# Kernel optimization log

Measured on AMD Instinct MI355X. Metric: run time of the kernel, lower is better.

## Reference

```python
"""Hybrid bidirectional encoder block (1 layer) with parallel gated token-mixer branches.

Inputs:  x (BATCH, SEQ, D_MODEL) float32 plus per-layer parameters stacked on a leading DEPTH axis.
Output:  (BATCH, SEQ, D_MODEL) = final RMSNorm of the residual stream.

Per layer:
  h = RMSNorm(x)
  one combined input projection of h -> columns partitioned into
     mixer A (grid GQA): q (8 heads), k, v (2 kv heads), SiLU gate path (1024)
     mixer B (dilated sliding-window attention): q, k, v for 3 head groups of 4 heads,
              SiLU gate path (512)
     two per-channel merge-gate logits (D_MODEL each, one per branch)
  A: per-head RMS-normalised q/k, 2-D axial rotary (row/col of a GRID_W-wide grid),
     bidirectional dense attention swept in 128-query blocks.
  B: partial rotary (theta 5e5, first quarter of head dims); each head group g uses a
     (window, dilation) pair and attends to keys at offsets 0, +-d, +-2d, ... +-window/2
     (keys gathered by stride); group outputs per head slot are combined with weights
     proportional to their softmax denominators.
  each branch output * SiLU(gate path) -> branch projection to D_MODEL
  merged = sigmoid(gA) * branchA + sigmoid(gB) * branchB -> output projection -> residual add
"""
import jax, jax.numpy as jnp
from jax import lax
import numpy as np

D_MODEL = 2048
BATCH = 4
SEQ = 2048
DEPTH = 1

HEAD_DIM = 128
GRID_W = 64
NORM_EPS = 1e-6
Q_BLOCK = 128

A_Q_HEADS = 8
A_KV_HEADS = 2
A_WIDTH = A_Q_HEADS * HEAD_DIM
A_KV_WIDTH = A_KV_HEADS * HEAD_DIM
AXIAL_THETA = 10000.0

B_PATTERNS = ((128, 1), (512, 4), (2048, 16))
B_GROUPS = len(B_PATTERNS)
B_HEADS_PER_GROUP = 4
B_WIDTH = B_HEADS_PER_GROUP * HEAD_DIM
PARTIAL_ROPE_DIM = HEAD_DIM // 4
ROPE_THETA = 500000.0

IN_SIZES = (A_WIDTH, A_KV_WIDTH, A_KV_WIDTH, A_WIDTH,
            B_GROUPS * B_WIDTH, B_GROUPS * B_WIDTH, B_GROUPS * B_WIDTH, B_WIDTH,
            D_MODEL, D_MODEL)
IN_COLS = sum(IN_SIZES)


def rms_norm(x, g):
    xf = x.astype(jnp.float32)
    y = xf * lax.rsqrt(jnp.mean(xf * xf, axis=-1, keepdims=True) + NORM_EPS)
    return (y * g.astype(jnp.float32)).astype(x.dtype)


def rope_angles(pos, dim, theta):
    expo = jnp.arange(0, dim, 2, dtype=jnp.float32) / dim
    inv_freq = 1.0 / jnp.power(jnp.asarray(theta, jnp.float32), expo)
    ang = pos.astype(jnp.float32)[:, None] * inv_freq[None, :]
    return jnp.cos(ang), jnp.sin(ang)


def apply_rotary(x, cos, sin):
    x1, x2 = jnp.split(x, 2, axis=-1)
    c = cos[None, :, None, :].astype(x.dtype)
    s = sin[None, :, None, :].astype(x.dtype)
    return jnp.concatenate([x1 * c - x2 * s, x1 * s + x2 * c], axis=-1)


def axial_rotary(x, row_id, col_id):
    half = HEAD_DIM // 2
    cr, sr = rope_angles(row_id, half, AXIAL_THETA)
    cc, sc = rope_angles(col_id, half, AXIAL_THETA)
    return jnp.concatenate([apply_rotary(x[..., :half], cr, sr),
                            apply_rotary(x[..., half:], cc, sc)], axis=-1)


def partial_rotary(x, pos):
    c, s = rope_angles(pos, PARTIAL_ROPE_DIM, ROPE_THETA)
    return jnp.concatenate([apply_rotary(x[..., :PARTIAL_ROPE_DIM], c, s),
                            x[..., PARTIAL_ROPE_DIM:]], axis=-1)


def grid_gqa_attention(q, k, v):
    B, S, Hq, D = q.shape
    G = Hq // A_KV_HEADS
    nb = S // Q_BLOCK
    scale = D ** -0.5
    qb = q.reshape(B, nb, Q_BLOCK, A_KV_HEADS, G, D).transpose(1, 0, 2, 3, 4, 5)

    def block(q_blk):
        s = jnp.einsum('bqhgd,bkhd->bhgqk', q_blk, k).astype(jnp.float32) * scale
        p = jax.nn.softmax(s, axis=-1).astype(v.dtype)
        return jnp.einsum('bhgqk,bkhd->bqhgd', p, v)

    o = lax.map(block, qb)
    return o.transpose(1, 0, 2, 3, 4, 5).reshape(B, S, Hq * D)


def dilated_band_attention(q, k, v, dilation, half):
    """Keys at offsets k*dilation, |k| <= half, around each query (self included).
    q/k/v (B,S,H,D) -> output (B,S,H,D), log-denominator (B,S,H) float32."""
    B, S, H, D = q.shape
    L = S // dilation
    C = half
    nblk = -(-L // C)
    Lp = nblk * C
    scale = D ** -0.5

    def by_stride(t):
        return t.reshape(B, L, dilation, H, D).transpose(0, 2, 1, 3, 4)

    qr, kr, vr = by_stride(q), by_stride(k), by_stride(v)
    qr = jnp.pad(qr, ((0, 0), (0, 0), (0, Lp - L), (0, 0), (0, 0)))
    kv_pad = ((0, 0), (0, 0), (C, Lp - L + C), (0, 0), (0, 0))
    kp = jnp.pad(kr, kv_pad).reshape(B, dilation, nblk + 2, C, H, D)
    vp = jnp.pad(vr, kv_pad).reshape(B, dilation, nblk + 2, C, H, D)

    def band(t):
        return jnp.concatenate([t[:, :, :-2], t[:, :, 1:-1], t[:, :, 2:]], axis=3)

    kband, vband = band(kp), band(vp)
    qb = qr.reshape(B, dilation, nblk, C, H, D)

    qi = jnp.arange(C)[:, None]
    kj = jnp.arange(3 * C)[None, :]
    rel = kj - C - qi
    kpos = jnp.arange(nblk)[:, None, None] * C + kj[None] - C
    valid = (jnp.abs(rel) <= half)[None] & (kpos >= 0) & (kpos < L)

    s = jnp.einsum('brnqhe,brnkhe->brnhqk', qb, kband).astype(jnp.float32) * scale
    s = jnp.where(valid[None, None, :, None], s, -1e30)
    m = jnp.max(s, axis=-1, keepdims=True)
    p = jnp.exp(s - m)
    l = jnp.sum(p, axis=-1)
    o = jnp.einsum('brnhqk,brnkhe->brnqhe', p.astype(v.dtype), vband)
    o = o / l.transpose(0, 1, 2, 4, 3)[..., None].astype(o.dtype)
    lse = (m[..., 0] + jnp.log(l)).transpose(0, 1, 2, 4, 3)

    o = o.reshape(B, dilation, Lp, H, D)[:, :, :L].transpose(0, 2, 1, 3, 4).reshape(B, S, H, D)
    lse = lse.reshape(B, dilation, Lp, H)[:, :, :L].transpose(0, 2, 1, 3).reshape(B, S, H)
    return o, lse


def setup_inputs(seed: int = 0) -> dict:
    key = jax.random.key(seed)
    ks = jax.random.split(key, 10)
    f32 = jnp.float32
    x = jax.random.normal(ks[0], (BATCH, SEQ, D_MODEL), f32)
    norm_gain = 1.0 + 0.02 * jax.random.normal(ks[1], (DEPTH, D_MODEL), f32)
    w_in = jax.random.normal(ks[2], (DEPTH, D_MODEL, IN_COLS), f32) * D_MODEL ** -0.5
    q_norm_gain = 1.0 + 0.02 * jax.random.normal(ks[3], (DEPTH, HEAD_DIM), f32)
    k_norm_gain = 1.0 + 0.02 * jax.random.normal(ks[4], (DEPTH, HEAD_DIM), f32)
    merge_gate_bias = 0.01 * jax.random.normal(ks[5], (DEPTH, 2, D_MODEL), f32)
    w_branch_a = jax.random.normal(ks[6], (DEPTH, A_WIDTH, D_MODEL), f32) * A_WIDTH ** -0.5
    w_branch_b = jax.random.normal(ks[7], (DEPTH, B_WIDTH, D_MODEL), f32) * B_WIDTH ** -0.5
    w_out = jax.random.normal(ks[8], (DEPTH, D_MODEL, D_MODEL), f32) * D_MODEL ** -0.5
    final_norm_gain = 1.0 + 0.02 * jax.random.normal(ks[9], (D_MODEL,), f32)
    return {"x": x, "norm_gain": norm_gain, "w_in": w_in, "q_norm_gain": q_norm_gain,
            "k_norm_gain": k_norm_gain, "merge_gate_bias": merge_gate_bias,
            "w_branch_a": w_branch_a, "w_branch_b": w_branch_b, "w_out": w_out,
            "final_norm_gain": final_norm_gain}


def reference(x, norm_gain, w_in, q_norm_gain, k_norm_gain, merge_gate_bias,
              w_branch_a, w_branch_b, w_out, final_norm_gain):
    B, S, _ = x.shape
    rows = S // GRID_W
    row_grid, col_grid = jnp.meshgrid(jnp.arange(rows, dtype=jnp.int32),
                                      jnp.arange(GRID_W, dtype=jnp.int32), indexing='ij')
    row_id, col_id = row_grid.reshape(-1), col_grid.reshape(-1)
    pos = jnp.arange(S, dtype=jnp.int32)
    split_at = [int(c) for c in np.cumsum(IN_SIZES)[:-1]]

    for l in range(DEPTH):
        h = rms_norm(x, norm_gain[l])
        proj = jnp.einsum('bsd,dc->bsc', h, w_in[l])
        qa, ka, va, ga, qb, kb, vb, gb, za, zb = jnp.split(proj, split_at, axis=-1)

        qa = axial_rotary(rms_norm(qa.reshape(B, S, A_Q_HEADS, HEAD_DIM), q_norm_gain[l]), row_id, col_id)
        ka = axial_rotary(rms_norm(ka.reshape(B, S, A_KV_HEADS, HEAD_DIM), k_norm_gain[l]), row_id, col_id)
        va = va.reshape(B, S, A_KV_HEADS, HEAD_DIM)
        ya = grid_gqa_attention(qa, ka, va) * jax.nn.silu(ga)
        pa = jnp.einsum('bsc,cd->bsd', ya, w_branch_a[l])

        nh = B_GROUPS * B_HEADS_PER_GROUP
        qb = partial_rotary(qb.reshape(B, S, nh, HEAD_DIM), pos).reshape(B, S, B_GROUPS, B_HEADS_PER_GROUP, HEAD_DIM)
        kb = partial_rotary(kb.reshape(B, S, nh, HEAD_DIM), pos).reshape(B, S, B_GROUPS, B_HEADS_PER_GROUP, HEAD_DIM)
        vb = vb.reshape(B, S, B_GROUPS, B_HEADS_PER_GROUP, HEAD_DIM)
        outs, lses = [], []
        for g, (window, dilation) in enumerate(B_PATTERNS):
            o_g, lse_g = dilated_band_attention(qb[:, :, g], kb[:, :, g], vb[:, :, g],
                                                dilation, window // (2 * dilation))
            outs.append(o_g)
            lses.append(lse_g)
        wts = jax.nn.softmax(jnp.stack(lses, axis=0), axis=0)
        ob = jnp.sum(wts[..., None].astype(x.dtype) * jnp.stack(outs, axis=0), axis=0)
        yb = ob.reshape(B, S, B_WIDTH) * jax.nn.silu(gb)
        pb = jnp.einsum('bsc,cd->bsd', yb, w_branch_b[l])

        merged = (jax.nn.sigmoid(za + merge_gate_bias[l, 0]) * pa
                  + jax.nn.sigmoid(zb + merge_gate_bias[l, 1]) * pb)
        x = x + jnp.einsum('bsd,de->bse', merged, w_out[l])

    return rms_norm(x, final_norm_gain)
```

## Files before the change

### kernel.hip

```cpp
#include <hip/hip_runtime.h>
#include <cstdio>
#include <cstdint>
#include <cmath>
__device__ __forceinline__ int fresh_lane() { int l; asm volatile("v_mbcnt_lo_u32_b32 %0, -1, 0\n\tv_mbcnt_hi_u32_b32 %0, -1, %0" : "=v"(l)); return l; }
namespace pg8 {
#define PG8_LAS __attribute__((address_space(3)))
typedef unsigned short bf16_t;
typedef short bf16x8 __attribute__((ext_vector_type(8)));
typedef float f32x4 __attribute__((ext_vector_type(4)));
typedef unsigned u32x4 __attribute__((ext_vector_type(4)));
typedef int v4i_t __attribute__((ext_vector_type(4)));
constexpr int BM = 256, BK = 64, HALF = 128, HTB = HALF * BK * 2  , STAGE_BYTES = 8 * HTB, NXCD = 8;

__host__ __device__ __forceinline__ int lds_byte(int r, int c) { const int st = (r >> 4) * 2 + (c >> 5), rr = r & 15, cc = c & 31, ob = rr * 64 + cc * 2; return st * 1024 + (ob ^ (((ob >> 9) & 1) << 5)); }
__host__ __device__ __forceinline__ void stage_rc(int b, int& R, int& C) { const int st = b / 1024, sb = b % 1024, swz = sb ^ (((sb >> 9) & 1) << 5); R = (st >> 1) * 16 + swz / 64; C = (st & 1) * 32 + (swz % 64) / 2; }
__host__ __device__ __forceinline__ int perm32(int rho) { const int n = rho >> 4, i = rho & 15; return 8 * (i >> 2) + 4 * n + (i & 3); }

struct Unit { int pm, pn; };
struct Gemm { const bf16_t* A; const bf16_t* Bt; int M, N, K; };

struct StaticOrder {
    int nM, nN, nwg, G, c, WGM;
    __host__ __device__ void init(int M, int N, int G_, int c_, int wgm = 4) { nM = M / BM; nN = N / BM; nwg = nM * nN; G = G_; c = c_; WGM = wgm; }
    __host__ __device__ bool next(int i, Unit& u) const { const long L = (long)i * G + c; if (L >= nwg) return false; unit_of((int)L, u); return true; }
    __host__ __device__ bool unit_of(int L, Unit& u) const {
        int wgid = L; { const int q = nwg / NXCD, r = nwg % NXCD, xcd = wgid % NXCD, off = wgid / NXCD; wgid = (xcd < r ? xcd * (q + 1) : r * (q + 1) + (xcd - r) * q) + off; }
        const int nig = WGM * nN, gid = wgid / nig, fm = gid * WGM, gsz = (nM - fm) < WGM ? (nM - fm) : WGM;
        u.pm = fm + ((wgid % nig) % gsz); u.pn = (wgid % nig) / gsz; return true;
    }
    __device__ __forceinline__ void a_ready(const Unit&) const {}
    __device__ __forceinline__ void done(const Unit&) const {}
};


typedef float f32x2_cv __attribute__((ext_vector_type(2))); typedef __bf16 bf16x2_cv __attribute__((ext_vector_type(2)));
__device__ __forceinline__ unsigned cvt_pk_bf16(float lo, float hi) { const f32x2_cv v = {lo, hi}; return __builtin_bit_cast(unsigned, __builtin_convertvector(v, bf16x2_cv)); }
typedef float f32x2 __attribute__((ext_vector_type(2)));

template <bool F8> struct EpiIn {
    static constexpr bool PERM = false, AFTER_DRAIN = false, FP8 = F8, INIT_ACC = false; static constexpr int HOOK_T = -1;
    bf16_t* O; int ldc; const float* cosa; const float* sina; const float* cosp; const float* sinp; const float* qg; const float* kg; const float* bias; bf16_t* SA; bf16_t* SB; PG8_LAS float* red; float eps; float sc;
    __device__ __forceinline__ static unsigned long long pk4(const f32x4 v) { return (unsigned long long)cvt_pk_bf16(v[0], v[1]) | ((unsigned long long)cvt_pk_bf16(v[2], v[3]) << 32); }
    __device__ __forceinline__ void operator()(const f32x4 (&acc)[2][2][4][2], const Unit& u, int wr, int wc, int fr_, int fq_) const {
        (void)fr_; (void)fq_; const int ln_ = fresh_lane(), fr = ln_ & 15, fq = ln_ >> 4;
        const int pn = F8 ? (u.pn < 14 ? u.pn : u.pn + 16) : u.pn + 14; const int row0 = u.pm * BM + wr * 64 + fr;
        if (pn < 5) {
#pragma unroll
            for (int ai = 0; ai < 2; ++ai)
#pragma unroll
                for (int m = 0; m < 4; ++m)
#pragma unroll
                    for (int bj = 0; bj < 2; ++bj) { const f32x4 v0 = (acc[ai][bj][m][0] * sc), v1 = (acc[ai][bj][m][1] * sc);
                        float ss = (v0[0] * v0[0] + v0[1] * v0[1]) + (v0[2] * v0[2] + v0[3] * v0[3]) + (v1[0] * v1[0] + v1[1] * v1[1]) + (v1[2] * v1[2] + v1[3] * v1[3]);
                        ss += __shfl_xor(ss, 16); ss += __shfl_xor(ss, 32);
                        if (fq == 0) red[(ai * HALF + wr * 64 + m * 16 + fr) * 8 + bj * 4 + wc] = ss; }
            asm volatile("s_waitcnt lgkmcnt(0)" ::: "memory"); __builtin_amdgcn_s_barrier(); asm volatile("" ::: "memory");
            const int half = wc >> 1, i0 = 16 * (wc & 1) + 4 * fq;
            const float* g = (pn < 4) ? qg : kg;
            const float qs = (pn < 4) ? 0.12751743082459868f : 1.f;
            const f32x4 g0 = *(const f32x4*)(g + 64 * half + i0) * qs, g1 = *(const f32x4*)(g + 64 * half + 32 + i0) * qs;
#pragma unroll
            for (int ai = 0; ai < 2; ++ai)
#pragma unroll
                for (int m = 0; m < 4; ++m) { const int row = row0 + ai * HALF + m * 16, sq = row & 2047, pos = half ? (sq & 63) : (sq >> 6);
                    const f32x4 c = *(const f32x4*)(cosa + pos * 32 + i0), sn = *(const f32x4*)(sina + pos * 32 + i0);
#pragma unroll
                    for (int bj = 0; bj < 2; ++bj) { const f32x4 pr = *(const PG8_LAS f32x4*)(red + (ai * HALF + wr * 64 + m * 16 + fr) * 8 + bj * 4);
                        const float rs = rsqrtf(((pr[0] + pr[1]) + (pr[2] + pr[3])) * (1.f / 128.f) + eps);
                        const f32x4 y0 = (acc[ai][bj][m][0] * sc) * rs * g0, y1 = (acc[ai][bj][m][1] * sc) * rs * g1;
                        const f32x4 lo = y0 * c - y1 * sn, hi = y0 * sn + y1 * c;
                        bf16_t* p = O + (size_t)row * ldc + pn * BM + bj * HALF + 64 * half + i0;
                        *(unsigned long long*)p = pk4(lo); *(unsigned long long*)(p + 32) = pk4(hi); } }
        } else if (pn >= 10 && pn < 22 && wc == 0) {
            const int i0 = 4 * fq;
#pragma unroll
            for (int ai = 0; ai < 2; ++ai)
#pragma unroll
                for (int m = 0; m < 4; ++m) { const int row = row0 + ai * HALF + m * 16, sq = row & 2047;
                    const f32x4 c = *(const f32x4*)(cosp + sq * 16 + i0), sn = *(const f32x4*)(sinp + sq * 16 + i0);
#pragma unroll
                    for (int bj = 0; bj < 2; ++bj) { const f32x4 y0 = (acc[ai][bj][m][0] * sc), y1 = (acc[ai][bj][m][1] * sc);
                        const f32x4 lo = y0 * c - y1 * sn, hi = y0 * sn + y1 * c;
                        bf16_t* p = O + (size_t)row * ldc + pn * BM + bj * HALF + i0;
                        *(unsigned long long*)p = pk4(lo); *(unsigned long long*)(p + 16) = pk4(hi); } }
        } else if (pn >= 30) {
            const int gq = pn - 30;
            const float* bs = bias + gq * HALF + wc * 32 + 8 * fq;
            const f32x4 a0 = *(const f32x4*)bs, a1 = *(const f32x4*)(bs + 4), b0 = *(const f32x4*)(bs + 2048), b1 = *(const f32x4*)(bs + 2048 + 4);
            const size_t fo = ((((size_t)(u.pm * 8 + (gq >> 1)) * 8 + (wr * 4 + wc)) * 16 + (gq & 1) * 4) * 64 + (fq * 16 + fr)) * 8;
#pragma unroll
            for (int ai = 0; ai < 2; ++ai)
#pragma unroll
                for (int m = 0; m < 4; ++m) { const f32x4 za0 = (acc[ai][0][m][0] * sc) + a0, za1 = (acc[ai][0][m][1] * sc) + a1, zb0 = (acc[ai][1][m][0] * sc) + b0, zb1 = (acc[ai][1][m][1] * sc) + b1;
                    float rr[8], ss[8];
#pragma unroll
                    for (int e = 0; e < 4; ++e) { const float ea0 = 1.f + __builtin_amdgcn_exp2f(za0[e] * -1.4426950408889634f), ea1 = 1.f + __builtin_amdgcn_exp2f(za1[e] * -1.4426950408889634f);
                        const float eb0 = 1.f + __builtin_amdgcn_exp2f(zb0[e] * -1.4426950408889634f), eb1 = 1.f + __builtin_amdgcn_exp2f(zb1[e] * -1.4426950408889634f);
                        rr[e] = eb0 * __builtin_amdgcn_rcpf(ea0); rr[4 + e] = eb1 * __builtin_amdgcn_rcpf(ea1); ss[e] = __builtin_amdgcn_rcpf(eb0); ss[4 + e] = __builtin_amdgcn_rcpf(eb1); }
                    u32x4 w; w.x = cvt_pk_bf16(rr[0], rr[1]); w.y = cvt_pk_bf16(rr[2], rr[3]); w.z = cvt_pk_bf16(rr[4], rr[5]); w.w = cvt_pk_bf16(rr[6], rr[7]);
                    __builtin_nontemporal_store(w, (u32x4*)(SA + fo + (ai * 8 + m) * 512));
                    w.x = cvt_pk_bf16(ss[0], ss[1]); w.y = cvt_pk_bf16(ss[2], ss[3]); w.z = cvt_pk_bf16(ss[4], ss[5]); w.w = cvt_pk_bf16(ss[6], ss[7]);
                    __builtin_nontemporal_store(w, (u32x4*)(SB + fo + (ai * 8 + m) * 512)); }
        } else {
            const bool act = (pn >= 6 && pn < 10) || pn == 28 || pn == 29;
            const int col0 = pn * BM + wc * 32 + 8 * fq;
#pragma unroll
            for (int ai = 0; ai < 2; ++ai)
#pragma unroll
                for (int m = 0; m < 4; ++m) { bf16_t* rowp = O + (size_t)(row0 + ai * HALF + m * 16) * ldc + col0;
#pragma unroll
                    for (int bj = 0; bj < 2; ++bj) { f32x4 v0 = (acc[ai][bj][m][0] * sc), v1 = (acc[ai][bj][m][1] * sc);
                        if (act) {
#pragma unroll
                            for (int e = 0; e < 4; ++e) { v0[e] = v0[e] * __builtin_amdgcn_rcpf(1.f + __builtin_amdgcn_exp2f(v0[e] * -1.4426950408889634f)); v1[e] = v1[e] * __builtin_amdgcn_rcpf(1.f + __builtin_amdgcn_exp2f(v1[e] * -1.4426950408889634f)); } }
                        u32x4 w; w.x = cvt_pk_bf16(v0[0], v0[1]); w.y = cvt_pk_bf16(v0[2], v0[3]); w.z = cvt_pk_bf16(v1[0], v1[1]); w.w = cvt_pk_bf16(v1[2], v1[3]);
                        *(u32x4*)(rowp + bj * HALF) = w; } }
        }
    }
};
struct EpiMerge2 {
    static constexpr bool PERM = false, AFTER_DRAIN = false, FP8 = false; static constexpr int HOOK_T = 16; static constexpr bool INIT_ACC = false;
    const bf16_t* SA; const bf16_t* SB; bf16_t* O; int ldc;
    __device__ __forceinline__ void mid(f32x4 (&acc)[2][2][4][2], const Unit& u, int wr, int wc, int fr, int fq) const {
        int lane = fq * 16 + fr; asm volatile("" : "+v"(lane));
        const size_t base = ((((size_t)(u.pm * 8 + u.pn) * 8 + (wr * 4 + wc)) * 16) * 64 + lane) * 8;
#pragma unroll
        for (int f = 0; f < 16; ++f) { const int ai = f >> 3, bj = (f >> 2) & 1, m = f & 3;
            const u32x4 a = __builtin_nontemporal_load((const u32x4*)(SA + base + f * 512));
            f32x4 r0, r1;
#pragma unroll
            for (int e = 0; e < 4; ++e) { const float q_lo = __uint_as_float(a[e] << 16), q_hi = __uint_as_float(a[e] & 0xffff0000u);
                if (e < 2) { r0[2 * e] = q_lo; r0[2 * e + 1] = q_hi; } else { r1[2 * e - 4] = q_lo; r1[2 * e - 3] = q_hi; } }
            acc[ai][bj][m][0] *= r0; acc[ai][bj][m][1] *= r1; }
    }
    __device__ __forceinline__ void operator()(const f32x4 (&acc)[2][2][4][2], const Unit& u, int wr, int wc, int fr_, int fq_) const {
        (void)fr_; (void)fq_; const int ln_ = fresh_lane(), fr = ln_ & 15, fq = ln_ >> 4;
        const int lane = fq * 16 + fr, row0 = u.pm * BM + wr * 64 + fr, col0 = u.pn * BM + wc * 32 + 8 * fq;
        const size_t base = ((((size_t)(u.pm * 8 + u.pn) * 8 + (wr * 4 + wc)) * 16) * 64 + lane) * 8;
        bf16_t* Oq = O; asm volatile("" : "+s"(Oq));
        const __amdgpu_buffer_rsrc_t rsO = __builtin_amdgcn_make_buffer_rsrc((void*)Oq, 0, 8192 * 2048 * 2, 0x00020000);
#pragma unroll
        for (int f = 0; f < 16; ++f) { const int ai = f >> 3, bj = (f >> 2) & 1, m = f & 3;
            const u32x4 b = __builtin_nontemporal_load((const u32x4*)(SB + base + f * 512));
            const f32x4 v0 = acc[ai][bj][m][0], v1 = acc[ai][bj][m][1];
            u32x4 w; w.x = cvt_pk_bf16(v0[0] * __uint_as_float(b[0] << 16), v0[1] * __uint_as_float(b[0] & 0xffff0000u)); w.y = cvt_pk_bf16(v0[2] * __uint_as_float(b[1] << 16), v0[3] * __uint_as_float(b[1] & 0xffff0000u));
            w.z = cvt_pk_bf16(v1[0] * __uint_as_float(b[2] << 16), v1[1] * __uint_as_float(b[2] & 0xffff0000u)); w.w = cvt_pk_bf16(v1[2] * __uint_as_float(b[3] << 16), v1[3] * __uint_as_float(b[3] & 0xffff0000u));
            __builtin_amdgcn_raw_buffer_store_b128(w, rsO, (int)(((size_t)(row0 + ai * HALF + m * 16) * ldc + col0 + bj * HALF) * 2), 0, 16); }
    }
};
struct EpiResidNorm {
    static constexpr bool PERM = false, AFTER_DRAIN = true, FP8 = false, INIT_ACC = true; static constexpr int HOOK_T = -1;
    const float* base; float* out; int ldc; const float* gain; float* xb; unsigned* cnt; int ntn; float eps;
    __device__ __forceinline__ void init(f32x4 (&acc)[2][2][4][2], const Unit& u, int wr, int wc, int fr, int fq) const {
        const int row0 = u.pm * BM + wr * 64 + fr, col0 = u.pn * BM + wc * 32 + 4 * fq;
#pragma unroll
        for (int ai = 0; ai < 2; ++ai)
#pragma unroll
            for (int m = 0; m < 4; ++m) { const size_t off = (size_t)(row0 + ai * HALF + m * 16) * ldc + col0;
#pragma unroll
                for (int bj = 0; bj < 2; ++bj)
#pragma unroll
                    for (int n = 0; n < 2; ++n) acc[ai][bj][m][n] = __builtin_nontemporal_load((const f32x4*)(base + off + bj * HALF + n * 16)); }
    }
    __device__ __forceinline__ void fused(f32x4 (&acc)[2][2][4][2], const Unit& u, int wr, int wc, int fr_, int fq_, PG8_LAS unsigned char* lds, int wid, int lane) const {
        (void)fr_; (void)fq_; const int ln_ = fresh_lane(), fr = ln_ & 15, fq = ln_ >> 4;
        PG8_LAS float* Pp = (PG8_LAS float*)lds;
        PG8_LAS float* Sr = (PG8_LAS float*)(lds + 4096);
        const int row0 = u.pm * BM + wr * 64 + fr, col0 = u.pn * BM + wc * 32 + 4 * fq;
#pragma unroll
        for (int ai = 0; ai < 2; ++ai)
#pragma unroll
            for (int m = 0; m < 4; ++m) { float ss = 0.f;
#pragma unroll
                for (int bj = 0; bj < 2; ++bj)
#pragma unroll
                    for (int n = 0; n < 2; ++n) { const f32x4 o = acc[ai][bj][m][n];
                        ss += (o[0] * o[0] + o[1] * o[1]) + (o[2] * o[2] + o[3] * o[3]); }
                ss += __shfl_xor(ss, 16); ss += __shfl_xor(ss, 32);
                if (fq == 0) Pp[(ai * HALF + wr * 64 + m * 16 + fr) * 4 + wc] = ss; }
        asm volatile("s_waitcnt lgkmcnt(0)" ::: "memory"); __builtin_amdgcn_s_barrier(); asm volatile("" ::: "memory");
        const int tid = wid * 64 + lane;
        if (tid < 256) { const f32x4 p = *(const PG8_LAS f32x4*)(Pp + tid * 4);
            __hip_atomic_store(xb + (size_t)(u.pm * BM + tid) * 8 + u.pn, (p[0] + p[1]) + (p[2] + p[3]), __ATOMIC_RELAXED, __HIP_MEMORY_SCOPE_AGENT); }
        asm volatile("s_waitcnt vmcnt(0)" ::: "memory"); __builtin_amdgcn_s_barrier(); asm volatile("" ::: "memory");
        if (tid == 0) __hip_atomic_fetch_add(cnt + 64 * u.pm, 1u, __ATOMIC_RELAXED, __HIP_MEMORY_SCOPE_AGENT);
        if (wid == 0) { unsigned spins = 0;
            while ((unsigned)__builtin_amdgcn_readfirstlane(__hip_atomic_load(cnt + 64 * u.pm, __ATOMIC_RELAXED, __HIP_MEMORY_SCOPE_AGENT)) < (unsigned)ntn) { __builtin_amdgcn_s_sleep(2); if (++spins > (1u << 22)) break; }
            __builtin_amdgcn_fence(__ATOMIC_ACQUIRE, "agent"); }
        asm volatile("s_waitcnt vmcnt(0) lgkmcnt(0)" ::: "memory"); __builtin_amdgcn_s_barrier(); asm volatile("" ::: "memory");
        if (tid < 256) { const float* slot = xb + (size_t)(u.pm * BM + tid) * 8; float tot = 0.f;
#pragma unroll
            for (int t = 0; t < 8; ++t) tot += __hip_atomic_load(slot + t, __ATOMIC_RELAXED, __HIP_MEMORY_SCOPE_AGENT);
            Sr[tid] = rsqrtf(tot * (1.0f / 2048.0f) + eps); }
        asm volatile("s_waitcnt lgkmcnt(0)" ::: "memory"); __builtin_amdgcn_s_barrier(); asm volatile("" ::: "memory");
#pragma unroll
        for (int bj = 0; bj < 2; ++bj)
#pragma unroll
            for (int n = 0; n < 2; ++n) { const f32x4 g = *(const f32x4*)(gain + col0 + bj * HALF + n * 16);
#pragma unroll
                for (int ai = 0; ai < 2; ++ai)
#pragma unroll
                    for (int m = 0; m < 4; ++m) { const int rl = ai * HALF + wr * 64 + m * 16 + fr; const float rs = Sr[rl];
                        __builtin_nontemporal_store(acc[ai][bj][m][n] * rs * g, (f32x4*)(out + (size_t)(u.pm * BM + rl) * ldc + col0 + bj * HALF + n * 16)); } }
    }
};

template <class Epi, class Sched, bool ALIGN_EPI = false, bool SP2 = false>
__device__ __forceinline__ void gemm_phase(PG8_LAS unsigned char* lds, const Gemm g, const Sched& S, const Epi& E, const int wave_) {
    const int wid = wave_, lane = fresh_lane(), tid = wid * 64 + lane, wr = wid >> 2, wc = wid & 3, fr = lane & 15, fq = lane >> 4;
    const int K = g.K, nt = K / BK;
    unsigned voffA[2], voffB[2];
#pragma unroll
    for (int i = 0; i < 2; ++i) { int R, C; stage_rc(tid * 16 + i * 8192, R, C); const int Rb = Epi::PERM ? ((R & ~31) + perm32(R & 31)) : R;
        voffA[i] = (unsigned)(R * K + C) * 2u; voffB[i] = (unsigned)(Rb * K + C) * 2u; }
    const unsigned kstep = (unsigned)(BK * 2);
    const unsigned hstep = (unsigned)HALF * (unsigned)K * 2u;
    const unsigned tstep = 2u * hstep;
    const __amdgpu_buffer_rsrc_t rs_voffA = __builtin_amdgcn_make_buffer_rsrc((void*)g.A, 0, (int)((unsigned)g.M * (unsigned)K * 2u), 0x00020000);
    const __amdgpu_buffer_rsrc_t rs_voffB = __builtin_amdgcn_make_buffer_rsrc((void*)g.Bt, 0, (int)((unsigned)g.N * (unsigned)K * 2u), 0x00020000);
    const unsigned ldsw = (unsigned)wid * 1024u;
    const int aoff = lds_byte(wr * 64 + fr, fq * 8), boff = lds_byte(wc * 32 + fr, fq * 8);
#define PG8_SA(b, h) (((b) * 2 + (h)) * HTB)
#define PG8_SB(b, h) ((4 + (b) * 2 + (h)) * HTB)
#define PG8_STAGE(bufoff, goff, voff) do { _Pragma("unroll") for (int _i = 0; _i < 2; ++_i) \
        __builtin_amdgcn_raw_ptr_buffer_load_lds(rs_##voff, (PG8_LAS void*)(lds + (bufoff) + ldsw + _i * 8192), 16, (int)(voff)[_i], (int)(goff), 0, 0); } while (0)
#define PG8_LDA(dst, b, h) do { _Pragma("unroll") for (int m = 0; m < 4; ++m) _Pragma("unroll") for (int k = 0; k < 2; ++k) dst[m][k] = *(const PG8_LAS bf16x8*)(lds + PG8_SA(b, h) + aoff + m * 2048 + k * 1024); } while (0)
#define PG8_LDB(dst, b, h) do { _Pragma("unroll") for (int n = 0; n < 2; ++n) _Pragma("unroll") for (int k = 0; k < 2; ++k) dst[n][k] = *(const PG8_LAS bf16x8*)(lds + PG8_SB(b, h) + boff + n * 2048 + k * 1024); } while (0)
#define PG8_CAT(x, y) __builtin_shufflevector(__builtin_bit_cast(v4i_t, x), __builtin_bit_cast(v4i_t, y), 0, 1, 2, 3, 4, 5, 6, 7)
#define PG8_MMA(ai, bj, At, Bt) do { __builtin_amdgcn_s_setprio(1); _Pragma("unroll") for (int m = 0; m < 4; ++m) _Pragma("unroll") for (int n = 0; n < 2; ++n) { \
        if constexpr (Epi::FP8) acc[ai][bj][m][n] = __builtin_amdgcn_mfma_scale_f32_16x16x128_f8f6f4(PG8_CAT(Bt[n][0], Bt[n][1]), PG8_CAT(At[m][0], At[m][1]), acc[ai][bj][m][n], 0, 0, 0, 0x7f7f7f7f, 0, 0x7f7f7f7f); \
        else { _Pragma("unroll") for (int k = 0; k < 2; ++k) acc[ai][bj][m][n] = __builtin_amdgcn_mfma_f32_16x16x32_bf16(Bt[n][k], At[m][k], acc[ai][bj][m][n], 0, 0, 0); } } \
        __builtin_amdgcn_s_setprio(0); } while (0)
#define PG8_WAIT_V(n) asm volatile("s_waitcnt vmcnt(" #n ")" ::: "memory")
#define PG8_WAIT_L(n) asm volatile("s_waitcnt lgkmcnt(" #n ")" ::: "memory")
#define PG8_BAR __builtin_amdgcn_s_barrier()
#define PG8_SCHED __builtin_amdgcn_sched_barrier(0)
    Unit cur, nxt; int ui = 0;
    if (!S.next(0, cur)) return;
    f32x4 acc[2][2][4][2];
    if constexpr (Epi::INIT_ACC) E.init(acc, cur, wr, wc, fr, fq);
    else {
#pragma unroll
    for (int a = 0; a < 2; ++a)
#pragma unroll
        for (int b = 0; b < 2; ++b)
#pragma unroll
            for (int m = 0; m < 4; ++m)
#pragma unroll
                for (int n = 0; n < 2; ++n) acc[a][b][m][n] = (f32x4){0.f, 0.f, 0.f, 0.f};
    }
    bf16x8 At[4][2], B0[2][2], B1[2][2];
    unsigned cA = (unsigned)cur.pm * tstep, cB = (unsigned)cur.pn * tstep;
    S.a_ready(cur);
    if constexpr (SP2) {
        PG8_STAGE(PG8_SB(0, 0), cB, voffB); PG8_STAGE(PG8_SB(0, 1), cB + hstep, voffB); PG8_STAGE(PG8_SA(0, 0), cA, voffA); PG8_STAGE(PG8_SA(0, 1), cA + hstep, voffA);
        if (wr == 1) PG8_BAR;
        PG8_WAIT_V(2); PG8_BAR;
        PG8_STAGE(PG8_SB(1, 0), cB + kstep, voffB); PG8_STAGE(PG8_SA(1, 0), cA + kstep, voffA); PG8_STAGE(PG8_SB(1, 1), cB + hstep + kstep, voffB);
        PG8_WAIT_V(6); PG8_BAR;
    } else {
        PG8_STAGE(PG8_SB(0, 0), cB, voffB); PG8_STAGE(PG8_SA(0, 0), cA, voffA); PG8_STAGE(PG8_SB(0, 1), cB + hstep, voffB); PG8_STAGE(PG8_SA(0, 1), cA + hstep, voffA);
        if (wr == 1) PG8_BAR;
        PG8_WAIT_V(4); PG8_BAR;
        PG8_STAGE(PG8_SB(1, 0), cB + kstep, voffB); PG8_STAGE(PG8_SA(1, 0), cA + kstep, voffA); PG8_STAGE(PG8_SB(1, 1), cB + hstep + kstep, voffB);
        PG8_WAIT_V(6); PG8_BAR;
    }
    for (;;) {
        const bool has_next = S.next(ui + 1, nxt);
        const unsigned nA = has_next ? (unsigned)nxt.pm * tstep : cA, nB = has_next ? (unsigned)nxt.pn * tstep : cB;
        for (int t = 0; t < nt; t += 2) {
            if constexpr (Epi::HOOK_T >= 0) { if (t == Epi::HOOK_T) E.mid(acc, cur, wr, wc, fr, fq); }
            const bool last = (t == nt - 2);
            const unsigned a1 = cA + (unsigned)(t + 1) * kstep;
            const unsigned a2 = last ? nA : cA + (unsigned)(t + 2) * kstep, b2 = last ? nB : cB + (unsigned)(t + 2) * kstep;
            const unsigned a3 = a2 + kstep, b3 = b2 + kstep;
            if (last && has_next) S.a_ready(nxt);
            if constexpr (SP2) {
            PG8_LDB(B0, 0, 0); PG8_LDB(B1, 0, 1); PG8_SCHED; PG8_LDA(At, 0, 0); PG8_STAGE(PG8_SA(1, 1), a1 + hstep, voffA);
            PG8_WAIT_V(8); PG8_WAIT_L(0); PG8_BAR; PG8_MMA(0, 0, At, B0); PG8_MMA(0, 1, At, B1); PG8_BAR; PG8_SCHED;
            PG8_LDA(At, 0, 1); PG8_STAGE(PG8_SB(0, 0), b2, voffB); PG8_STAGE(PG8_SB(0, 1), b2 + hstep, voffB); PG8_STAGE(PG8_SA(0, 0), a2, voffA);
            PG8_WAIT_V(8); PG8_WAIT_L(0); PG8_BAR; PG8_MMA(1, 0, At, B0); PG8_MMA(1, 1, At, B1); PG8_BAR; PG8_SCHED;
            PG8_LDB(B0, 1, 0); PG8_LDB(B1, 1, 1); PG8_SCHED; PG8_LDA(At, 1, 0); PG8_STAGE(PG8_SA(0, 1), a2 + hstep, voffA);
            PG8_WAIT_V(8); PG8_WAIT_L(0); PG8_BAR; PG8_MMA(0, 0, At, B0); PG8_MMA(0, 1, At, B1); PG8_BAR; PG8_SCHED;
            PG8_LDA(At, 1, 1); PG8_STAGE(PG8_SB(1, 0), b3, voffB); PG8_STAGE(PG8_SB(1, 1), b3 + hstep, voffB); PG8_STAGE(PG8_SA(1, 0), a3, voffA);
            PG8_WAIT_V(8); PG8_WAIT_L(0); PG8_BAR; PG8_MMA(1, 0, At, B0); PG8_MMA(1, 1, At, B1); PG8_BAR; PG8_SCHED;
            } else {
            PG8_LDB(B0, 0, 0); PG8_SCHED; PG8_LDA(At, 0, 0); PG8_STAGE(PG8_SA(1, 1), a1 + hstep, voffA);
            PG8_WAIT_L(8); PG8_BAR; PG8_WAIT_L(0); PG8_MMA(0, 0, At, B0); PG8_BAR; PG8_SCHED;
            PG8_LDB(B1, 0, 1); PG8_STAGE(PG8_SB(0, 0), b2, voffB);
            PG8_BAR; PG8_WAIT_L(0); PG8_MMA(0, 1, At, B1); PG8_BAR;
            PG8_LDA(At, 0, 1); PG8_STAGE(PG8_SA(0, 0), a2, voffA);
            PG8_BAR; PG8_WAIT_L(0); PG8_MMA(1, 0, At, B0); PG8_BAR; PG8_SCHED;
            PG8_STAGE(PG8_SB(0, 1), b2 + hstep, voffB);
            PG8_WAIT_V(6); PG8_BAR; PG8_MMA(1, 1, At, B1); PG8_BAR;
            PG8_LDB(B0, 1, 0); PG8_SCHED; PG8_LDA(At, 1, 0); PG8_STAGE(PG8_SA(0, 1), a2 + hstep, voffA);
            PG8_WAIT_L(8); PG8_BAR; PG8_WAIT_L(0); PG8_MMA(0, 0, At, B0); PG8_BAR; PG8_SCHED;
            PG8_LDB(B1, 1, 1); PG8_STAGE(PG8_SB(1, 0), b3, voffB);
            PG8_BAR; PG8_WAIT_L(0); PG8_MMA(0, 1, At, B1); PG8_BAR;
            PG8_LDA(At, 1, 1); PG8_STAGE(PG8_SA(1, 0), a3, voffA);
            PG8_BAR; PG8_WAIT_L(0); PG8_MMA(1, 0, At, B0); PG8_BAR; PG8_SCHED;
            PG8_STAGE(PG8_SB(1, 1), b3 + hstep, voffB);
            PG8_WAIT_V(6); PG8_BAR; PG8_MMA(1, 1, At, B1); PG8_BAR;
            }
        }
        if constexpr (ALIGN_EPI) { if (wr == 0) PG8_BAR; }
        if constexpr (!Epi::AFTER_DRAIN) { E(acc, cur, wr, wc, fr, fq); S.done(cur); }
        if (!has_next) break;
#pragma unroll
        for (int a = 0; a < 2; ++a)
#pragma unroll
            for (int b = 0; b < 2; ++b)
#pragma unroll
                for (int m = 0; m < 4; ++m)
#pragma unroll
                    for (int n = 0; n < 2; ++n) acc[a][b][m][n] = (f32x4){0.f, 0.f, 0.f, 0.f};
        cur = nxt; cA = nA; cB = nB; ++ui;
        if constexpr (ALIGN_EPI) { if (wr == 1) PG8_BAR; }
    }
    PG8_WAIT_V(0);
    if constexpr (!ALIGN_EPI) { if (wr == 0) PG8_BAR; }
    PG8_BAR;
    if constexpr (Epi::AFTER_DRAIN) { E.fused(acc, cur, wr, wc, fr, fq, lds, wid, lane); S.done(cur); }
#undef PG8_SA
#undef PG8_SB
#undef PG8_STAGE
#undef PG8_LDA
#undef PG8_LDB
#undef PG8_MMA
#undef PG8_CAT
#undef PG8_WAIT_V
#undef PG8_WAIT_L
#undef PG8_BAR
#undef PG8_SCHED
}
}

namespace att {
using bf16 = unsigned short;
constexpr int   D = 128, NW = 8, QBLK = 32, KVBLK = 64;
constexpr float SCALE = 0.088388347648318440f;
constexpr float THR = 8.f;
constexpr int SDEPTH = 2;
constexpr int LDQ = 7680, LDK = 7680;
constexpr int LDY = 1536;
constexpr size_t SHM_V = KVBLK * D * 2, SHM_K = KVBLK * D * 2, SHM_ATTN = 2 * SHM_V + 2 * SHM_K + NW * 64 * 4;
__device__ __forceinline__ float bf2f_(bf16 h) { return __uint_as_float(((unsigned)h) << 16); }
__device__ __forceinline__ bf16 f2bf_(float f) { unsigned u = __float_as_uint(f); return (bf16)((u + 0x7fffu + ((u >> 16) & 1u)) >> 16); }
using bf16x8 = __attribute__((ext_vector_type(8))) short;
using s16x4  = __attribute__((ext_vector_type(4))) short;
using f32x16 = __attribute__((ext_vector_type(16))) float;
using f32x8  = __attribute__((ext_vector_type(8))) float;
using u32x4  = __attribute__((ext_vector_type(4))) unsigned;
using f32x4_ = __attribute__((ext_vector_type(4))) float;
#define KSWZ(row, colB) ((row) * 256 + ((colB) ^ (((row) & 7) << 4)))
#define SBAR() __builtin_amdgcn_sched_barrier(0)
__device__ __forceinline__ int crow(int r, int hi) { return (r & 3) + 8 * (r >> 2) + 4 * hi; }
__device__ __forceinline__ unsigned cvtpk(float lo, float hi) {
  typedef float f32x2_c __attribute__((ext_vector_type(2))); typedef __bf16 bf16x2_c __attribute__((ext_vector_type(2)));
  const f32x2_c v = {lo, hi}; return __builtin_bit_cast(unsigned, __builtin_convertvector(v, bf16x2_c));
}
template <typename TIn> struct Stage;
template <> struct Stage<bf16>  { using T = bf16x8;
  __device__ static __forceinline__ T ld8(const bf16* p) { return *reinterpret_cast<const bf16x8*>(p); }
  __device__ static __forceinline__ bf16x8 tobf(T x) { return x; } };
template <> struct Stage<float> { using T = f32x8;
  __device__ static __forceinline__ T ld8(const float* p) { return *reinterpret_cast<const f32x8*>(p); }
  __device__ static __forceinline__ bf16x8 tobf(T x) {
    u32x4 w = {cvtpk(x[0], x[1]), cvtpk(x[2], x[3]), cvtpk(x[4], x[5]), cvtpk(x[6], x[7])}; return *reinterpret_cast<bf16x8*>(&w); } };

template <bool PRE = false> __device__ __forceinline__ void partialSM(f32x16& p0, f32x16& p1, float& m_reg, float& mn, float& alpha) {
  constexpr float C = PRE ? 1.f : SCALE * 1.4426950408889634f;
  float pmax = p0[0]; for (int r = 1; r < 16; ++r) pmax = fmaxf(pmax, p0[r]); for (int r = 0; r < 16; ++r) pmax = fmaxf(pmax, p1[r]);
  { auto rr = __builtin_amdgcn_permlane32_swap(__float_as_uint(pmax), __float_as_uint(pmax), false, false);
    pmax = fmaxf(__uint_as_float(rr[0]), __uint_as_float(rr[1])); }
  if (__builtin_expect(__all(pmax - m_reg <= (PRE ? THR * 1.4426950408889634f : THR / SCALE)), 1)) { mn = m_reg; alpha = 1.f; }
  else { mn = fmaxf(m_reg, pmax); alpha = __builtin_amdgcn_exp2f((m_reg - mn) * C); m_reg = mn; }
  float mnC = -mn * C;
  for (int r = 0; r < 16; ++r) p0[r] = fmaf(p0[r], C, mnC); for (int r = 0; r < 16; ++r) p1[r] = fmaf(p1[r], C, mnC);
  for (int r = 0; r < 16; ++r) p0[r] = __builtin_amdgcn_exp2f(p0[r]);
}
__device__ __forceinline__ void finishSM(f32x16& p0, f32x16& p1, float alpha, float& l_reg, bf16x8& pa0, bf16x8& pa1, bf16x8& pa2, bf16x8& pa3) {
  for (int r = 0; r < 16; ++r) p1[r] = __builtin_amdgcn_exp2f(p1[r]);
  float ps = 0; for (int r = 0; r < 16; ++r) ps += p0[r]; for (int r = 0; r < 16; ++r) ps += p1[r];
  { auto rr = __builtin_amdgcn_permlane32_swap(__float_as_uint(ps), __float_as_uint(ps), false, false);
    ps = __uint_as_float(rr[0]) + __uint_as_float(rr[1]); }
  l_reg = l_reg * alpha + ps;
#define PK4(P, BASE, OUT) do { unsigned a0 = cvtpk(P[BASE + 0], P[BASE + 1]), a1 = cvtpk(P[BASE + 2], P[BASE + 3]);   \
    unsigned b0 = cvtpk(P[BASE + 4], P[BASE + 5]), b1 = cvtpk(P[BASE + 6], P[BASE + 7]);                              \
    auto r0 = __builtin_amdgcn_permlane32_swap(a0, b0, false, false); auto r1 = __builtin_amdgcn_permlane32_swap(a1, b1, false, false); \
    u32x4 w = {r0[0], r1[0], r0[1], r1[1]}; OUT = *reinterpret_cast<bf16x8*>(&w); } while (0)
  PK4(p0, 0, pa0); PK4(p0, 8, pa1); PK4(p1, 0, pa2); PK4(p1, 8, pa3);
#undef PK4
}
__device__ __forceinline__ void half_f(f32x16& p, float& l_reg, bf16x8& o0, bf16x8& o1) {
  for (int r = 0; r < 16; ++r) p[r] = __builtin_amdgcn_exp2f(p[r]);
  float ps = 0; for (int r = 0; r < 16; ++r) ps += p[r];
  l_reg += ps;
#define PK4(P, BASE, OUT) do { unsigned a0 = cvtpk(P[BASE + 0], P[BASE + 1]), a1 = cvtpk(P[BASE + 2], P[BASE + 3]);   \
    unsigned b0 = cvtpk(P[BASE + 4], P[BASE + 5]), b1 = cvtpk(P[BASE + 6], P[BASE + 7]);                              \
    auto r0 = __builtin_amdgcn_permlane32_swap(a0, b0, false, false); auto r1 = __builtin_amdgcn_permlane32_swap(a1, b1, false, false); \
    u32x4 w = {r0[0], r1[0], r0[1], r1[1]}; OUT = *reinterpret_cast<bf16x8*>(&w); } while (0)
  PK4(p, 0, o0); PK4(p, 8, o1);
#undef PK4
}
__device__ __forceinline__ void qkt(f32x16& p0, f32x16& p1, const bf16* Ks, const bf16x8* qr, int r32, int hi) {
  p0 = f32x16{}; p1 = f32x16{};
  for (int d0 = 0; d0 < 8; ++d0) { int cb = (d0 * 16 + hi * 8) * 2;
    bf16x8 b0 = *reinterpret_cast<const bf16x8*>((const char*)Ks + KSWZ(r32, cb));
    bf16x8 b1 = *reinterpret_cast<const bf16x8*>((const char*)Ks + KSWZ(32 + r32, cb));
    p0 = __builtin_amdgcn_mfma_f32_32x32x16_bf16(b0, qr[d0], p0, 0, 0, 0);
    p1 = __builtin_amdgcn_mfma_f32_32x32x16_bf16(b1, qr[d0], p1, 0, 0, 0); }
}
__device__ __forceinline__ int v_st(int k, int c) { const int kk = (k & ~0xC) | ((k & 4) << 1) | ((k & 8) >> 1); return ((kk >> 3) * 4 + (c >> 5)) * 512 + ((kk & 7) * 32 + (c & 31)) * 2; }
__device__ __forceinline__ int v_rd_base(int lane) { return ((lane & 3) << 3) | (((lane >> 2) & 3) << 6) | (((lane >> 4) & 1) << 5) | (((lane >> 5) & 1) << 8); }
constexpr int v_rd_off(int d0, int ks, int half) { return d0 * 512 + ks * 4096 + half * 2048; }
template <int OFF> __device__ __forceinline__ s16x4 tr_read(int vb) {
  s16x4 r; asm volatile("ds_read_b64_tr_b16 %0, %1 offset:%2" : "=&v"(r) : "v"(vb), "i"(OFF) : "memory"); return r;
}
template <int D0> __device__ __forceinline__ void pv_one(f32x16& od, int vb, bf16x8 pa0, bf16x8 pa1, bf16x8 pa2, bf16x8 pa3) {
  const s16x4 l0 = tr_read<v_rd_off(D0, 0, 0)>(vb), h0 = tr_read<v_rd_off(D0, 0, 1)>(vb), l1 = tr_read<v_rd_off(D0, 1, 0)>(vb), h1 = tr_read<v_rd_off(D0, 1, 1)>(vb);
  const s16x4 l2 = tr_read<v_rd_off(D0, 2, 0)>(vb), h2 = tr_read<v_rd_off(D0, 2, 1)>(vb), l3 = tr_read<v_rd_off(D0, 3, 0)>(vb), h3 = tr_read<v_rd_off(D0, 3, 1)>(vb);
  asm volatile("s_waitcnt lgkmcnt(0)" ::: "memory"); SBAR();
#define PK(L, H) (bf16x8){L[0], L[1], L[2], L[3], H[0], H[1], H[2], H[3]}
  od = __builtin_amdgcn_mfma_f32_32x32x16_bf16(pa0, PK(l0, h0), od, 0, 0, 0);
  od = __builtin_amdgcn_mfma_f32_32x32x16_bf16(pa1, PK(l1, h1), od, 0, 0, 0);
  od = __builtin_amdgcn_mfma_f32_32x32x16_bf16(pa2, PK(l2, h2), od, 0, 0, 0);
  od = __builtin_amdgcn_mfma_f32_32x32x16_bf16(pa3, PK(l3, h3), od, 0, 0, 0);
#undef PK
}
__device__ __forceinline__ void pv_d0(f32x16* o, int vb, bf16x8 pa0, bf16x8 pa1, bf16x8 pa2, bf16x8 pa3) {
  pv_one<0>(o[0], vb, pa0, pa1, pa2, pa3); pv_one<1>(o[1], vb, pa0, pa1, pa2, pa3); pv_one<2>(o[2], vb, pa0, pa1, pa2, pa3); pv_one<3>(o[3], vb, pa0, pa1, pa2, pa3);
}

template <bool FAST> __device__ __forceinline__ void attn_dense_body(const bf16* __restrict__ Qb, const bf16* __restrict__ Kh, const bf16* __restrict__ Vh,
                                                const bf16* __restrict__ Gb, bf16* __restrict__ Yb, int seq, char* lds, const int wave_) {
  using TQ = bf16; using St = Stage<bf16>; using SQ = Stage<TQ>;
  constexpr int SDEPTH = FAST ? 2 : 2;
  const int wid = wave_, lane = fresh_lane(), tid = wid * 64 + lane, r32 = lane & 31, hi = lane >> 5;
  bf16* V_lds = (bf16*)lds; bf16* K_lds = (bf16*)(lds + 2 * SHM_V);
  float* ws = (float*)(lds + 2 * SHM_V + 2 * SHM_K) + wid * 64; float* li_l = ws; float* al_l = ws + 32;
  float m_reg = -1e30f, l_reg = 0; f32x16 o[4] = {}; bf16x8 qr[8];
  const TQ* Qw = Qb + (long)(wid * QBLK + r32) * LDQ + hi * 8;
#pragma unroll
  for (int d0 = 0; d0 < 8; ++d0) qr[d0] = SQ::tobf(SQ::ld8(Qw + d0 * 16));
  const int sr = tid >> 4, sc = (tid & 15) * 8, vst0 = v_st(sr, sc), vst1 = v_st(32 + sr, sc);
  const unsigned toff = (unsigned)(sr * LDK + sc);
  const int vb0 = (int)(uintptr_t)V_lds + v_rd_base(lane);
  struct { typename St::T vs0, vs1, ks0, ks1; } sr_[SDEPTH];
#define SLOAD(i, k0) do { const bf16* vb_ = Vh + (long)(k0) * LDK; const bf16* kb_ = Kh + (long)(k0) * LDK; \
    sr_[i].vs0 = St::ld8(vb_ + toff); sr_[i].vs1 = St::ld8(vb_ + 32 * LDK + toff); \
    sr_[i].ks0 = St::ld8(kb_ + toff); sr_[i].ks1 = St::ld8(kb_ + 32 * LDK + toff); } while (0)
#define SWRITE(b, i) do { *(bf16x8*)((char*)V_lds + (b) * SHM_V + vst0) = St::tobf(sr_[i].vs0);          \
    *(bf16x8*)((char*)V_lds + (b) * SHM_V + vst1) = St::tobf(sr_[i].vs1); int kc = sc * 2;               \
    *(bf16x8*)((char*)K_lds + (b) * SHM_K + KSWZ(sr, kc)) = St::tobf(sr_[i].ks0);                       \
    *(bf16x8*)((char*)K_lds + (b) * SHM_K + KSWZ(32 + sr, kc)) = St::tobf(sr_[i].ks1); } while (0)
#define SWAIT() do { if constexpr (SDEPTH == 2) asm volatile("s_waitcnt vmcnt(4)" ::: "memory"); else asm volatile("s_waitcnt vmcnt(0)" ::: "memory"); } while (0)
#define RESC(a) do { if (__any((a) < 1.f)) { if (hi == 0) al_l[r32] = (a); asm volatile("s_waitcnt lgkmcnt(0)" ::: "memory"); \
    for (int d = 0; d < 4; ++d) for (int r = 0; r < 16; ++r) o[d][r] *= al_l[crow(r, hi)]; } } while (0)
  f32x16 pA0, pA1, pB0, pB1; float mnA, mnB, alA, alB; bf16x8 pa0, pa1, pa2, pa3, na0, na1; const int NT = seq / KVBLK;
  constexpr int SE = 0, SO = SDEPTH - 1;
  SLOAD(SE, 0); asm volatile("s_waitcnt vmcnt(0)" ::: "memory"); SWRITE(0, SE); __syncthreads();
  qkt(pA0, pA1, K_lds, qr, r32, hi); if constexpr (FAST) half_f(pA0, l_reg, na0, na1); else partialSM<true>(pA0, pA1, m_reg, mnA, alA);
  SLOAD(SO, KVBLK); if constexpr (SDEPTH == 2) { if (2 < NT) SLOAD(SE, 2 * KVBLK); }
  SWAIT(); SWRITE(1, SO); __syncthreads();
  for (int j = 1; j + 1 < NT; j += 2) {
    SBAR(); qkt(pB0, pB1, (bf16*)((char*)K_lds + SHM_K), qr, r32, hi);
    if constexpr (FAST) { pa0 = na0; pa1 = na1; half_f(pA1, l_reg, pa2, pa3); } else finishSM(pA0, pA1, alA, l_reg, pa0, pa1, pa2, pa3); SBAR();
    SLOAD(SO, (j + SDEPTH) * KVBLK); SBAR();
    pv_d0(o, vb0, pa0, pa1, pa2, pa3); if constexpr (FAST) half_f(pB0, l_reg, na0, na1); else partialSM<true>(pB0, pB1, m_reg, mnB, alB);
    __syncthreads(); SWAIT(); SWRITE(0, SE);
    if constexpr (!FAST) RESC(alB); __syncthreads();
    SBAR(); qkt(pA0, pA1, K_lds, qr, r32, hi);
    if constexpr (FAST) { pa0 = na0; pa1 = na1; half_f(pB1, l_reg, pa2, pa3); } else finishSM(pB0, pB1, alB, l_reg, pa0, pa1, pa2, pa3); SBAR();
    if (SDEPTH == 1 || j + 3 < NT) SLOAD(SE, (j + 1 + SDEPTH) * KVBLK); SBAR();
    pv_d0(o, vb0 + (int)SHM_V, pa0, pa1, pa2, pa3); if constexpr (FAST) half_f(pA0, l_reg, na0, na1); else partialSM<true>(pA0, pA1, m_reg, mnA, alA);
    __syncthreads(); SWAIT(); SWRITE(1, SO);
    if constexpr (!FAST) RESC(alA); __syncthreads();
  }
  SBAR(); qkt(pB0, pB1, (bf16*)((char*)K_lds + SHM_K), qr, r32, hi);
  if constexpr (FAST) { pa0 = na0; pa1 = na1; half_f(pA1, l_reg, pa2, pa3); } else finishSM(pA0, pA1, alA, l_reg, pa0, pa1, pa2, pa3); SBAR();
  pv_d0(o, vb0, pa0, pa1, pa2, pa3); if constexpr (FAST) half_f(pB0, l_reg, na0, na1); else partialSM<true>(pB0, pB1, m_reg, mnB, alB);
  __syncthreads(); if constexpr (!FAST) RESC(alB);
  if constexpr (FAST) { pa0 = na0; pa1 = na1; half_f(pB1, l_reg, pa2, pa3); } else finishSM(pB0, pB1, alB, l_reg, pa0, pa1, pa2, pa3); SBAR();
  pv_d0(o, vb0 + (int)SHM_V, pa0, pa1, pa2, pa3);
  if constexpr (FAST) { auto rr = __builtin_amdgcn_permlane32_swap(__float_as_uint(l_reg), __float_as_uint(l_reg), false, false); l_reg = __uint_as_float(rr[0]) + __uint_as_float(rr[1]); }
  if (hi == 0) li_l[r32] = l_reg; asm volatile("s_waitcnt lgkmcnt(0)" ::: "memory");
  float rli[16];
#pragma unroll
  for (int r = 0; r < 16; ++r) rli[r] = __builtin_amdgcn_rcpf(li_l[crow(r, hi)]);
  __syncthreads();
  { float* stg = (float*)(lds + wid * 16384);
#pragma unroll
    for (int r = 0; r < 16; ++r) { const int orow = crow(r, hi);
#pragma unroll
      for (int d0 = 0; d0 < 4; ++d0) stg[orow * 128 + d0 * 32 + r32] = o[d0][r] * rli[r]; }
    asm volatile("s_waitcnt lgkmcnt(0)" ::: "memory");
    const int ch = lane & 15, rb = lane >> 4;
    const bf16* Gw = Gb + (long)(wid * QBLK + rb) * LDQ + ch * 8; const int yoff = ((wid * QBLK + rb) * LDY + ch * 8) * 2;
    bf16* Yq = Yb; asm volatile("" : "+s"(Yq));
    const __amdgpu_buffer_rsrc_t rsY = __builtin_amdgcn_make_buffer_rsrc((void*)Yq, 0, 0x40000000, 0x00020000);
    u32x4 gq[8];
#pragma unroll
    for (int i = 0; i < 8; ++i) gq[i] = *(const u32x4*)(Gw + (long)(4 * i) * LDQ);
#pragma unroll
    for (int i = 0; i < 8; ++i) { const float* sp = stg + (4 * i + rb) * 128 + ch * 8;
      const f32x4_ a = *(const f32x4_*)sp, b = *(const f32x4_*)(sp + 4); u32x4 w;
      w[0] = cvtpk(a[0] * __uint_as_float(gq[i][0] << 16), a[1] * __uint_as_float(gq[i][0] & 0xffff0000u));
      w[1] = cvtpk(a[2] * __uint_as_float(gq[i][1] << 16), a[3] * __uint_as_float(gq[i][1] & 0xffff0000u));
      w[2] = cvtpk(b[0] * __uint_as_float(gq[i][2] << 16), b[1] * __uint_as_float(gq[i][2] & 0xffff0000u));
      w[3] = cvtpk(b[2] * __uint_as_float(gq[i][3] << 16), b[3] * __uint_as_float(gq[i][3] & 0xffff0000u));
      __builtin_amdgcn_raw_buffer_store_b128(w, rsY, yoff + (4 * i) * LDY * 2, 0, 16); } }
  __syncthreads();
#undef SLOAD
#undef SWRITE
#undef SWAIT
#undef RESC
}

__device__ __forceinline__ void attn_band_unit(const bf16* __restrict__ P, bf16* __restrict__ OG, float* __restrict__ LSE, int g, int b, int h, int blk, int cqb, int ckb, int cvb, int seqlen, int ntok, char* lds, const int wave_) {
  using St = Stage<bf16>;
  const int wid = wave_, lane = fresh_lane(), tid = wid * 64 + lane, r32 = lane & 31, hi = lane >> 5;
  bf16* V_lds = (bf16*)lds; bf16* K_lds = (bf16*)(lds + 2 * SHM_V);
  float* ws = (float*)(lds + 2 * SHM_V + 2 * SHM_K) + wid * 64; float* li_l = ws; float* al_l = ws + 32;
  const int dil = (g == 0) ? 1 : (g == 1 ? 4 : 16), head = g * 4 + h;
  int rq, lq0, ntile, t_lo, res0;
  if (g < 2) { const int kb = (g == 0) ? blk : (blk & 1), nt_all = seqlen / dil / 64; res0 = (g == 0) ? 0 : (blk >> 1);
    rq = res0; lq0 = 256 * kb + 32 * wid; t_lo = (4 * kb - 1 < 0) ? 0 : 4 * kb - 1; const int t_hi = (4 * kb + 5 > nt_all) ? nt_all : 4 * kb + 5; ntile = t_hi - t_lo; }
  else { res0 = 2 * blk; rq = res0 + (wid >> 2); lq0 = 32 * (wid & 3); t_lo = 0; ntile = 4; }
  const long tok0 = (long)b * seqlen;
  const bf16* Pq = P + cqb + head * D; const bf16* Pk = P + ckb + head * D; const bf16* Pv = P + cvb + head * D;
  float m_reg = -1e30f, l_reg = 0; f32x16 o[4] = {}; bf16x8 qr[8];
  { const bf16* Qw = Pq + (tok0 + (long)(lq0 + r32) * dil + rq) * LDQ + hi * 8;
#pragma unroll
    for (int d0 = 0; d0 < 8; ++d0) qr[d0] = St::ld8(Qw + d0 * 16); }
  const int sr = tid >> 4, sc = (tid & 15) * 8, vst0 = v_st(sr, sc), vst1 = v_st(32 + sr, sc);
  const int vb0 = (int)(uintptr_t)V_lds + v_rd_base(lane);
  typename St::T vs0, vs1, ks0, ks1, vt0, vt1, kt0, kt1;
#define TILE_RK(tt) ((g < 2) ? res0 : res0 + ((tt) >> 1))
#define TILE_LK0(tt) ((g < 2) ? 64 * (t_lo + (tt)) : 64 * ((tt) & 1))
#define BLOAD(tt, V0, V1, K0, K1) do { const int rk_ = TILE_RK(tt), lk_ = TILE_LK0(tt); const long ta = (tok0 + (long)(lk_ + sr) * dil + rk_) * LDK + sc, tb = (tok0 + (long)(lk_ + 32 + sr) * dil + rk_) * LDK + sc; \
    V0 = St::ld8(Pv + ta); V1 = St::ld8(Pv + tb); K0 = St::ld8(Pk + ta); K1 = St::ld8(Pk + tb); } while (0)
#define BWRITE(V0, V1, K0, K1) do { *(bf16x8*)((char*)V_lds + vst0) = V0; *(bf16x8*)((char*)V_lds + vst1) = V1; const int kc = sc * 2; \
    *(bf16x8*)((char*)K_lds + KSWZ(sr, kc)) = K0; *(bf16x8*)((char*)K_lds + KSWZ(32 + sr, kc)) = K1; } while (0)
#define BCOMPUTE(tt) do { const int rk = TILE_RK(tt), lk0 = TILE_LK0(tt); \
    const bool need = (rk == rq) && (lk0 + 63 >= lq0 - 64) && (lk0 <= lq0 + 95); \
    if (need) { \
      f32x16 p0, p1; float mn, alpha; bf16x8 pa0, pa1, pa2, pa3; \
      qkt(p0, p1, K_lds, qr, r32, hi); \
      const int dd = lk0 - lq0 - r32 + 4 * hi;                      \
      _Pragma("unroll") for (int r = 0; r < 16; ++r) { const int d0_ = dd + (r & 3) + 8 * (r >> 2), d1_ = d0_ + 32; \
        if (d0_ < -64 || d0_ > 64) p0[r] = -INFINITY; if (d1_ < -64 || d1_ > 64) p1[r] = -INFINITY; } \
      partialSM(p0, p1, m_reg, mn, alpha); \
      if (__any(alpha < 1.f)) { if (hi == 0) al_l[r32] = alpha; asm volatile("s_waitcnt lgkmcnt(0)" ::: "memory"); \
        _Pragma("unroll") for (int d = 0; d < 4; ++d) _Pragma("unroll") for (int r = 0; r < 16; ++r) o[d][r] *= al_l[crow(r, hi)]; } \
      finishSM(p0, p1, alpha, l_reg, pa0, pa1, pa2, pa3); SBAR(); \
      pv_d0(o, vb0, pa0, pa1, pa2, pa3); \
    } } while (0)
  BLOAD(0, vs0, vs1, ks0, ks1); if (ntile > 1) BLOAD(1, vt0, vt1, kt0, kt1);
  for (int tt = 0; tt < ntile; tt += 2) {
    __syncthreads();
    BWRITE(vs0, vs1, ks0, ks1);
    __syncthreads();
    if (tt + 2 < ntile) BLOAD(tt + 2, vs0, vs1, ks0, ks1);
    BCOMPUTE(tt);
    if (tt + 1 < ntile) {
      __syncthreads();
      BWRITE(vt0, vt1, kt0, kt1);
      __syncthreads();
      if (tt + 3 < ntile) BLOAD(tt + 3, vt0, vt1, kt0, kt1);
      BCOMPUTE(tt + 1);
    }
  }
#undef BWRITE
#undef BCOMPUTE
#undef BLOAD
#undef TILE_RK
#undef TILE_LK0
  if (hi == 0) li_l[r32] = l_reg; asm volatile("s_waitcnt lgkmcnt(0)" ::: "memory");
  float rli[16];
#pragma unroll
  for (int r = 0; r < 16; ++r) rli[r] = __builtin_amdgcn_rcpf(li_l[crow(r, hi)]);
  __syncthreads();
  { float* stg = (float*)(lds + wid * 16384);
#pragma unroll
    for (int r = 0; r < 16; ++r) { const int orow = crow(r, hi);
#pragma unroll
      for (int d0 = 0; d0 < 4; ++d0) stg[orow * 128 + d0 * 32 + r32] = o[d0][r] * rli[r]; }
    asm volatile("s_waitcnt lgkmcnt(0)" ::: "memory");
    const int ch = lane & 15, rb = lane >> 4;
    bf16* OGq = OG; asm volatile("" : "+s"(OGq));
    const __amdgpu_buffer_rsrc_t rsOG = __builtin_amdgcn_make_buffer_rsrc((void*)OGq, 0, 3 * 8192 * 512 * 2, 0x00020000);
#pragma unroll
    for (int i = 0; i < 8; ++i) { const int row = 4 * i + rb; const float* sp = stg + row * 128 + ch * 8;
      const f32x4_ a = *(const f32x4_*)sp, b = *(const f32x4_*)(sp + 4); u32x4 w;
      w[0] = cvtpk(a[0], a[1]); w[1] = cvtpk(a[2], a[3]); w[2] = cvtpk(b[0], b[1]); w[3] = cvtpk(b[2], b[3]);
      __builtin_amdgcn_raw_buffer_store_b128(w, rsOG, (int)(((long)g * ntok * 512 + h * D + ch * 8 + (tok0 + (long)(lq0 + row) * dil + rq) * 512) * 2), 0, 16); } }
  if (hi == 0) __hip_atomic_store(LSE + ((long)g * ntok + tok0 + (long)(lq0 + r32) * dil + rq) * 4 + h, m_reg * SCALE + __logf(l_reg), __ATOMIC_RELAXED, __HIP_MEMORY_SCOPE_AGENT);
  __syncthreads();
}
}

typedef unsigned short bf16_t;
constexpr int BATCH = 4, SEQ = 2048, DM = 2048, NTOK = BATCH * SEQ, NC = 11776;
constexpr int C_QA = 0, C_KA = 1024, C_VA = 1280, C_GA = 1536, C_QB = 2560, C_KB = 4096, C_VB = 5632, C_GB = 7168, C_ZA = 7680, C_ZB = 9728;
constexpr float EPS = 1e-6f;
constexpr float H8_SCALE = 4.0f, W8_SCALE = 64.0f;
constexpr size_t MiB = 1u << 20;
constexpr int PITCH = 7680;
constexpr size_t WS_CTL = 0, WS_TAB = 1 * MiB, WS_XB = 1 * MiB + 512 * 1024, WS_WTIN = 2 * MiB, WS_WTAB = 48 * MiB, WS_WTO = 54 * MiB, WS_HB = 64 * MiB, WS_P = 96 * MiB, WS_Y = 216 * MiB, WS_OG = 240 * MiB, WS_LSE = 264 * MiB,
                 WS_SA = 266 * MiB, WS_SB = 298 * MiB, WS_H8 = 330 * MiB, WS_WTZ8 = 346 * MiB, WS_END = 361 * MiB;

#define LAS __attribute__((address_space(3)))
typedef float f32x4 __attribute__((ext_vector_type(4)));
typedef unsigned v4u __attribute__((ext_vector_type(4)));
constexpr int NWAVES = 8;
constexpr int LDS_BYTES = 147456;

__device__ __forceinline__ float bf2f(bf16_t h) { return __uint_as_float(((unsigned)h) << 16); }
__device__ __forceinline__ unsigned f2bf_u(float f) { unsigned u = __float_as_uint(f); return (u + 0x7fffu + ((u >> 16) & 1u)) >> 16; }
__device__ __forceinline__ bf16_t f2bf(float f) { return (bf16_t)f2bf_u(f); }
__device__ __forceinline__ unsigned pk2(float lo, float hi) { return f2bf_u(lo) | (f2bf_u(hi) << 16); }
__device__ __forceinline__ float wave_sum(float v) {
#pragma unroll
    for (int o = 1; o < 64; o <<= 1) v += __shfl_xor(v, o);
    return v;
}

__device__ __forceinline__ int colmap(int kind, int p) {
    const int bj = p >> 7, wc = (p >> 5) & 3, n = (p >> 4) & 1, fq = (p >> 2) & 3, j = p & 3;
    const int gen = 128 * bj + 32 * wc + 8 * fq + 4 * n + j;
    if (kind == 0) return p;
    if (kind == 1) return gen;
    if (kind == 2) return 128 * bj + 64 * (wc >> 1) + 32 * n + 16 * (wc & 1) + 4 * fq + j;
    return wc == 0 ? p : gen;
}
__device__ __forceinline__ int kind_in(int pn) { return pn < 5 ? 2 : ((pn >= 10 && pn < 22) ? 3 : 1); }

struct TrSrc { const float* W; int N; bf16_t* WT; int ldt, koff, kindsel; unsigned char* wt8; int n8; };
__device__ __forceinline__ void tr_load(const TrSrc& t, int item, int lane, f32x4 (&v)[8]) {
    const int nblk = t.N / 32, kb = item / nblk, nb = item % nblk, k0 = 64 * kb, n0 = 32 * nb;
    const int np = n0 + 4 * (lane & 7), pn = np >> 8;
    const int kind = t.kindsel < 0 ? kind_in(pn) : t.kindsel;
    const int pq = np & 255;
    const int scol = (t.wt8 != nullptr && pn >= 30) ? (pq < 128 ? 7680 : 9728) + 128 * (pn - 30) + colmap(1, pq & 127) : (pn << 8) + colmap(kind, pq);
    const float* src = t.W + (size_t)(k0 + (lane >> 3)) * t.N + scol;
#pragma unroll
    for (int i = 0; i < 8; ++i) v[i] = __builtin_nontemporal_load((const f32x4*)(src + (size_t)(8 * i) * t.N));
}
__device__ __forceinline__ void tr_store(const TrSrc& t, int item, int lane, const f32x4 (&v)[8], LAS float* scr) {
    const int nblk = t.N / 32, kb = item / nblk, nb = item % nblk, k0 = 64 * kb, n0 = 32 * nb;
    { LAS float* d = scr + (lane >> 3) * 33 + 4 * (lane & 7);
#pragma unroll
      for (int i = 0; i < 8; ++i) { d[i * 264 + 0] = v[i][0]; d[i * 264 + 1] = v[i][1]; d[i * 264 + 2] = v[i][2]; d[i * 264 + 3] = v[i][3]; } }
    asm volatile("s_waitcnt lgkmcnt(0)" ::: "memory");
    const int c = lane & 7;
    const int pn_ = n0 >> 8; const bool is8 = t.wt8 != nullptr && (n0 >= t.n8 || pn_ < 14);
    const int n8row = n0 >= t.n8 ? n0 - t.n8 + 14 * 256 : n0;
    if (is8) {
#pragma unroll
        for (int j = 0; j < 4; ++j) { const int n = (lane >> 3) + 8 * j; const LAS float* sp = scr + (8 * c) * 33 + n;
            int lo = 0, hi = 0;
            lo = __builtin_amdgcn_cvt_pk_fp8_f32(sp[0 * 33] * W8_SCALE, sp[1 * 33] * W8_SCALE, lo, false); lo = __builtin_amdgcn_cvt_pk_fp8_f32(sp[2 * 33] * W8_SCALE, sp[3 * 33] * W8_SCALE, lo, true);
            hi = __builtin_amdgcn_cvt_pk_fp8_f32(sp[4 * 33] * W8_SCALE, sp[5 * 33] * W8_SCALE, hi, false); hi = __builtin_amdgcn_cvt_pk_fp8_f32(sp[6 * 33] * W8_SCALE, sp[7 * 33] * W8_SCALE, hi, true);
            *(unsigned long long*)(t.wt8 + (size_t)(n8row + n) * t.ldt + k0 + 8 * c) = (unsigned long long)(unsigned)lo | ((unsigned long long)(unsigned)hi << 32); }
    } else {
#pragma unroll
    for (int j = 0; j < 4; ++j) { const int n = (lane >> 3) + 8 * j; const LAS float* sp = scr + (8 * c) * 33 + n;
        v4u o; o.x = pk2(sp[0 * 33], sp[1 * 33]); o.y = pk2(sp[2 * 33], sp[3 * 33]); o.z = pk2(sp[4 * 33], sp[5 * 33]); o.w = pk2(sp[6 * 33], sp[7 * 33]);
        *(v4u*)(t.WT + (size_t)(n0 + n) * t.ldt + t.koff + k0 + 8 * c) = o; }
    }
    asm volatile("s_waitcnt lgkmcnt(0)" ::: "memory");
}
__device__ __forceinline__ void tr_matrix(const TrSrc& t, int nitems, int gw, int NGW, int lane, LAS float* scr) {
    f32x4 a[8], b[8];
    int it = gw;
    if (it < nitems) tr_load(t, it, lane, a);
    for (; it < nitems; it += 2 * NGW) {
        const bool hb = it + NGW < nitems;
        if (hb) tr_load(t, it + NGW, lane, b);
        tr_store(t, it, lane, a, scr);
        if (hb) { if (it + 2 * NGW < nitems) tr_load(t, it + 2 * NGW, lane, a); tr_store(t, it + NGW, lane, b, scr); }
    }
}
__device__ __forceinline__ void rms_row_load(const float* xrow, int lane, f32x4 (&v)[8]) {
    const f32x4* xr = (const f32x4*)xrow + lane;
#pragma unroll
    for (int j = 0; j < 8; ++j) v[j] = __builtin_nontemporal_load(xr + 64 * j);
}
__device__ __forceinline__ void rms_row_store(const f32x4 (&v)[8], const float* gain, bf16_t* orow, unsigned char* orow8, int lane) {
    const f32x4* gr = (const f32x4*)gain + lane; float s = 0.f;
#pragma unroll
    for (int j = 0; j < 8; ++j) s += (v[j].x * v[j].x + v[j].y * v[j].y) + (v[j].z * v[j].z + v[j].w * v[j].w);
    const float rs = rsqrtf(wave_sum(s) * (1.f / DM) + EPS);
    unsigned long long* o8 = (unsigned long long*)orow + lane;
    unsigned* q8 = (unsigned*)orow8 + lane;
#pragma unroll
    for (int j = 0; j < 8; ++j) { const f32x4 g = gr[64 * j]; const f32x4 y = v[j] * rs * g;
        o8[64 * j] = (unsigned long long)pk2(y.x, y.y) | ((unsigned long long)pk2(y.z, y.w) << 32);
        int w = 0; w = __builtin_amdgcn_cvt_pk_fp8_f32(y.x * H8_SCALE, y.y * H8_SCALE, w, false); w = __builtin_amdgcn_cvt_pk_fp8_f32(y.z * H8_SCALE, y.w * H8_SCALE, w, true);
        q8[64 * j] = (unsigned)w; }
}
__device__ __forceinline__ void rms_rows(const float* x, const float* gain, bf16_t* H, unsigned char* H8, int m0, int step, int nrows, int lane) {
    f32x4 a[8], b[8];
    int m = m0;
    if (m < nrows) rms_row_load(x + (size_t)m * DM, lane, a);
    for (; m < nrows; m += 2 * step) {
        const bool hb = m + step < nrows;
        if (hb) rms_row_load(x + (size_t)(m + step) * DM, lane, b);
        rms_row_store(a, gain, H + (size_t)m * DM, H8 + (size_t)m * DM, lane);
        if (hb) { if (m + 2 * step < nrows) rms_row_load(x + (size_t)(m + 2 * step) * DM, lane, a); rms_row_store(b, gain, H + (size_t)(m + step) * DM, H8 + (size_t)(m + step) * DM, lane); }
    }
}

#define XB_TMO      128
#define XB_XCNT(j)  (256  + 64 * (j))
#define XB_XSUB(j)  (1280 + 64 * (j))
#define XB_XGEN(j)  (2304 + 64 * (j))
#define XB_TOP      3328
#define XB_TOPGEN   3392
#define XCD_BAR_WORDS 3456
#define XB_SPIN_CAP (1u << 18)

__device__ __forceinline__ unsigned xb_ld(unsigned* p)              { return __hip_atomic_load(p, __ATOMIC_RELAXED, __HIP_MEMORY_SCOPE_AGENT); }
__device__ __forceinline__ unsigned xb_add(unsigned* p, unsigned v) { return __hip_atomic_fetch_add(p, v, __ATOMIC_RELAXED, __HIP_MEMORY_SCOPE_AGENT); }
__device__ __forceinline__ unsigned xb_xcc_id() { return (unsigned)__builtin_amdgcn_s_getreg((3 << 11) | 20) & 0xFu; }
#define XB_SPIN(cond, bar) do { unsigned _sp = 0; while (cond) { __builtin_amdgcn_s_sleep(1); \
    if ((++_sp & 255u) == 0u) { if (xb_ld(&(bar)[XB_TMO])) break; if (_sp > XB_SPIN_CAP) { atomicAdd(&(bar)[XB_TMO], 1u); break; } } } } while (0)

struct XcdBarrier {
    unsigned* bar; unsigned x;
    volatile LAS unsigned* st;
};

__device__ __forceinline__ XcdBarrier xcd_barrier_post(unsigned* bar, volatile LAS unsigned* st) {
    XcdBarrier b; b.bar = bar; b.x = xb_xcc_id(); b.st = st;
    if (threadIdx.x == 0) (void)xb_add(&bar[XB_XCNT(b.x)], 1u);
    return b;
}
__device__ __forceinline__ void xcd_barrier_complete(unsigned* bar, unsigned x, unsigned& nloc, unsigned& nx) {
    const unsigned G = gridDim.x * gridDim.y * gridDim.z;
    unsigned sum, cnt, mine, sp = 0u;
    for (;;) {
        sum = 0u; cnt = 0u; mine = 0u;
#pragma unroll
        for (unsigned j = 0; j < 16; ++j) { const unsigned c = xb_ld(&bar[XB_XCNT(j)]); sum += c; cnt += (c > 0u) ? 1u : 0u; mine = (j == x) ? c : mine; }
        if (sum == G) break;
        __builtin_amdgcn_s_sleep(1);
        if ((++sp & 255u) == 0u) { if (xb_ld(&bar[XB_TMO])) break; if (sp > XB_SPIN_CAP) { atomicAdd(&bar[XB_TMO], 1u); break; } }
    }
    nloc = mine > 0u ? mine : 1u; nx = cnt > 0u ? cnt : 1u;
}

__device__ __forceinline__ void xcd_barrier(const XcdBarrier& b, const int wave_) {
    asm volatile("s_waitcnt vmcnt(0)" ::: "memory");
    __syncthreads();
    if (wave_ == 0 && fresh_lane() == 0) {
        unsigned* bar = b.bar;
        __builtin_amdgcn_s_waitcnt(0);
        unsigned nloc = b.st[0], nx = b.st[1];
        if (nloc == 0u) { xcd_barrier_complete(bar, b.x, nloc, nx); b.st[0] = nloc; b.st[1] = nx; }
        const unsigned old = xb_add(&bar[XB_XSUB(b.x)], 1u);
        const unsigned gen = old / nloc;
        if (old + 1u == (gen + 1u) * nloc) {
            __builtin_amdgcn_fence(__ATOMIC_RELEASE, "agent");
            asm volatile("s_waitcnt vmcnt(0)" ::: "memory");
            const unsigned og = xb_add(&bar[XB_TOP], 1u);
            const unsigned tg = og / nx;
            if (og + 1u == (tg + 1u) * nx) xb_add(&bar[XB_TOPGEN], 1u);
            else XB_SPIN(xb_ld(&bar[XB_TOPGEN]) == tg, bar);
            __builtin_amdgcn_fence(__ATOMIC_ACQUIRE, "agent");
            xb_add(&bar[XB_XGEN(b.x)], 1u);
            asm volatile("s_waitcnt vmcnt(0)" ::: "memory");
        } else {
            XB_SPIN(xb_ld(&bar[XB_XGEN(b.x)]) == gen, bar);
            __builtin_amdgcn_fence(__ATOMIC_ACQUIRE, "agent");
            asm volatile("s_waitcnt vmcnt(0)" ::: "memory");
        }
    }
    __syncthreads();
}

struct Args { const float* in[10]; float* out; unsigned char* ws; int ph_lo, ph_hi; };

__global__ void __launch_bounds__(NWAVES * 64, 2) mk_fwd(Args args) {
    extern __shared__ __attribute__((aligned(16))) unsigned char lds[];
    const int wave = __builtin_amdgcn_readfirstlane((int)threadIdx.x >> 6);
#define TID_LANE const int lane = fresh_lane(); const int tid = wave * 64 + lane; (void)tid; (void)lane;
    const int G = gridDim.x, bx = blockIdx.x;
    const int vcu = (G % 8 == 0) ? (bx % 8) * (G / 8) + bx / 8 : bx;
    unsigned char* ws = args.ws;
    const float* x = args.in[0]; const float* ng = args.in[1]; const float* w_in = args.in[2];
    bf16_t* WT_IN = (bf16_t*)(ws + WS_WTIN); bf16_t* HB = (bf16_t*)(ws + WS_HB); bf16_t* P = (bf16_t*)(ws + WS_P);
    float* COSA = (float*)(ws + WS_TAB); float* SINA = COSA + 2048; float* COSP = COSA + 4096; float* SINP = COSP + 32768;
    bf16_t* OG = (bf16_t*)(ws + WS_OG); float* LSE = (float*)(ws + WS_LSE); unsigned* CTL = (unsigned*)(ws + WS_CTL) + 4096;
    bf16_t* WT_AB = (bf16_t*)(ws + WS_WTAB); bf16_t* WT_O = (bf16_t*)(ws + WS_WTO); bf16_t* Y = (bf16_t*)(ws + WS_Y); bf16_t* MG = HB; unsigned char* H8 = ws + WS_H8; unsigned char* WTZ8 = ws + WS_WTZ8; bf16_t* SA = (bf16_t*)(ws + WS_SA); bf16_t* SB = (bf16_t*)(ws + WS_SB); float* XB = (float*)(ws + WS_XB); unsigned* PCNT = (unsigned*)(ws + WS_CTL) + 8192; unsigned* PC2 = (unsigned*)(ws + WS_CTL) + 10240;
    const int lo = args.ph_lo, hi = args.ph_hi;
    volatile LAS unsigned* MISC = (volatile LAS unsigned*)((LAS unsigned char*)lds + 131072 + 320);
    if (threadIdx.x < 32) MISC[threadIdx.x] = 0u;
    __syncthreads();
    XcdBarrier bar = xcd_barrier_post((unsigned*)(ws + WS_CTL), MISC + 8);
#define GRID_BAR() xcd_barrier(bar, wave)
#define IN(k) (lo <= (k) && (k) < hi)
#define BOTH(k) (IN(k) && IN((k) + 1))
    if (IN(0)) { TID_LANE
        LAS float* scr = (LAS float*)((LAS unsigned char*)lds + wave * 16384);
        const int gw = vcu * NWAVES + wave, NGW = G * NWAVES;
        constexpr int I_IN = (DM / 64) * (NC / 32);
        { const TrSrc t{w_in, NC, WT_IN, DM, 0, -1, WTZ8, 7680}; tr_matrix(t, I_IN, gw, NGW, lane, scr); }
        for (int i = bx * (NWAVES * 64) + tid; i < 2048 + 32768; i += G * NWAVES * 64) {
            if (i < 2048) { const int pos = i >> 5, fi = i & 31; const float a = (float)pos * (1.0f / powf(10000.0f, (float)fi / 32.0f)); COSA[i] = cosf(a); SINA[i] = sinf(a); }
            else { const int k = i - 2048, pos = k >> 4, fi = k & 15; const float a = (float)pos * (1.0f / powf(500000.0f, (float)fi / 16.0f)); COSP[k] = cosf(a); SINP[k] = sinf(a); }
        }
        rms_rows(x, ng, HB, H8, gw, NGW, NTOK, lane);
        if (BOTH(0)) GRID_BAR();
    }
    if (IN(1)) { TID_LANE
        const float dsc = 1.0f / (H8_SCALE * W8_SCALE);
        {
            pg8::Gemm g{HB, WT_IN + (size_t)14 * 256 * DM, NTOK, 16 * 256, DM}; pg8::StaticOrder S; S.init(NTOK, 16 * 256, G, bx, 8);
            pg8::EpiIn<false> E{P, PITCH, COSA, SINA, COSP, SINP, args.in[3], args.in[4], args.in[5], SA, SB, (LAS float*)((LAS unsigned char*)lds + 131072 + 1024), EPS, 1.0f};
            pg8::gemm_phase<pg8::EpiIn<false>, pg8::StaticOrder, true, true>((LAS unsigned char*)lds, g, S, E, wave);
        }
        {
            pg8::Gemm g8{(const bf16_t*)H8, (const bf16_t*)WTZ8, NTOK, 30 * 256, DM / 2}; pg8::StaticOrder S8; S8.init(NTOK, 30 * 256, G, bx, 4);
            pg8::EpiIn<true> E8{P, PITCH, COSA, SINA, COSP, SINP, args.in[3], args.in[4], args.in[5], SA, SB, (LAS float*)((LAS unsigned char*)lds + 131072 + 1024), EPS, dsc};
            pg8::gemm_phase<pg8::EpiIn<true>, pg8::StaticOrder, true, true>((LAS unsigned char*)lds, g8, S8, E8, wave);
        }
        const int nheavy = ((NTOK / 256) * 30) % G;
        {
            const int first = nheavy > 0 ? nheavy : 0, nidle = G - first;
            if (bx >= first) {
                LAS float* scr = (LAS float*)((LAS unsigned char*)lds + wave * 16384);
                const int gw2 = (bx - first) * NWAVES + wave, NGW2 = nidle * NWAVES;
                constexpr int I_A = (1024 / 64) * (DM / 32), I_B = (512 / 64) * (DM / 32), I_O = (DM / 64) * (DM / 32);
                { const TrSrc t{args.in[6], DM, WT_AB, 1536, 0, 1, nullptr, 0}; tr_matrix(t, I_A, gw2, NGW2, lane, scr); }
                { const TrSrc t{args.in[7], DM, WT_AB, 1536, 1024, 1, nullptr, 0}; tr_matrix(t, I_B, gw2, NGW2, lane, scr); }
                { const TrSrc t{args.in[8], DM, WT_O, DM, 0, 0, nullptr, 0}; tr_matrix(t, I_O, gw2, NGW2, lane, scr); }
            }
        }
        if (BOTH(1)) GRID_BAR();
    }
    if (IN(2)) { TID_LANE
        float gmq = 0.f, gmk = 0.f;
        { const int gl_ = fresh_lane(); const float* gqp = args.in[3]; const float* gkp = args.in[4]; gmq = fmaxf(fabsf(gqp[gl_]), fabsf(gqp[gl_ + 64])); gmk = fmaxf(fabsf(gkp[gl_]), fabsf(gkp[gl_ + 64]));
#pragma unroll
          for (int o = 32; o > 0; o >>= 1) { gmq = fmaxf(gmq, __shfl_xor(gmq, o)); gmk = fmaxf(gmk, __shfl_xor(gmk, o)); } }
        const bool bounded = __builtin_amdgcn_readfirstlane((16.33f * 1.02f * gmq * gmk <= 60.f) ? 1 : 0) != 0;
        for (int u = bx; u < 384; u += G) {
            const int blk = u & 7, h = (u >> 3) & 3, b = (u >> 5) & 3, g = u >> 7;
            att::attn_band_unit(P, OG, LSE, g, b, h, blk, C_QB, C_KB, C_VB, SEQ, NTOK, (char*)lds, wave);
        }
        asm volatile("s_waitcnt vmcnt(0)" ::: "memory"); __syncthreads();
        if (tid == 0) __hip_atomic_fetch_add(CTL, 1u, __ATOMIC_RELAXED, __HIP_MEMORY_SCOPE_AGENT);
        for (int u = bx; u < 256; u += G) {
            const int pair = u & 7, inner = u >> 3, b = pair >> 1, hkv = pair & 1, hq = hkv * 4 + (inner >> 3), qb = inner & 7;
            const size_t row0 = (size_t)b * SEQ + qb * 256;
            if (bounded) att::attn_dense_body<true>(P + row0 * PITCH + C_QA + hq * 128, P + (size_t)b * SEQ * PITCH + C_KA + hkv * 128, P + (size_t)b * SEQ * PITCH + C_VA + hkv * 128,
                                 P + row0 * PITCH + C_GA + hq * 128, Y + row0 * 1536 + hq * 128, SEQ, (char*)lds, wave);
            else att::attn_dense_body<false>(P + row0 * PITCH + C_QA + hq * 128, P + (size_t)b * SEQ * PITCH + C_KA + hkv * 128, P + (size_t)b * SEQ * PITCH + C_VA + hkv * 128,
                                 P + row0 * PITCH + C_GA + hq * 128, Y + row0 * 1536 + hq * 128, SEQ, (char*)lds, wave);
            if (G == 256) { asm volatile("s_waitcnt vmcnt(0)" ::: "memory"); __syncthreads();
                if (wave == 0 && fresh_lane() == 0) __hip_atomic_fetch_add(PC2 + 64 * (b * 8 + qb), 1u, __ATOMIC_RELAXED, __HIP_MEMORY_SCOPE_AGENT); }
        }
        const int mfirst = (384 - G > 0 && 384 - G < G) ? 384 - G : 0, nmerge = G - mfirst;
        if (bx >= mfirst) {
            const int tid = wave * 64 + fresh_lane();
            if (tid == 0) { unsigned spins = 0; while (__hip_atomic_load(CTL, __ATOMIC_RELAXED, __HIP_MEMORY_SCOPE_AGENT) < (unsigned)G) { __builtin_amdgcn_s_sleep(4); if (++spins > (1u << 24)) break; }
                __builtin_amdgcn_fence(__ATOMIC_ACQUIRE, "agent"); asm volatile("s_waitcnt vmcnt(0)" ::: "memory"); }
            __syncthreads();
            const int mj = bx - mfirst, mbase = (G == 256) ? (256 * (mj >> 2) + 64 * (mj & 3)) * 64 : mj * (NWAVES * 64), mend = (G == 256) ? mbase + 64 * 64 : NTOK * 64, mstep = (G == 256) ? NWAVES * 64 : nmerge * NWAVES * 64;
            const __amdgpu_buffer_rsrc_t rsYm = __builtin_amdgcn_make_buffer_rsrc((void*)Y, 0, NTOK * 1536 * 2, 0x00020000);
            for (int c0 = mbase + tid; c0 < mend; c0 += 2 * mstep) {
                v4u a0[2], a1[2], a2[2], gz[2]; float e0[2], e1[2], e2[2]; int tok[2], c8[2]; bool ok[2];
#pragma unroll
                for (int q = 0; q < 2; ++q) { const int ci = c0 + q * mstep; ok[q] = ci < mend; const int cj = ok[q] ? ci : c0; tok[q] = cj >> 6; c8[q] = (cj & 63) * 8; const int h = c8[q] >> 7;
                    e0[q] = LSE[((size_t)0 * NTOK + tok[q]) * 4 + h]; e1[q] = LSE[((size_t)1 * NTOK + tok[q]) * 4 + h]; e2[q] = LSE[((size_t)2 * NTOK + tok[q]) * 4 + h];
                    a0[q] = *(const v4u*)(OG + ((size_t)0 * NTOK + tok[q]) * 512 + c8[q]); a1[q] = *(const v4u*)(OG + ((size_t)1 * NTOK + tok[q]) * 512 + c8[q]); a2[q] = *(const v4u*)(OG + ((size_t)2 * NTOK + tok[q]) * 512 + c8[q]);
                    gz[q] = *(const v4u*)(P + (size_t)tok[q] * PITCH + C_GB + c8[q]); }
#pragma unroll
                for (int q = 0; q < 2; ++q) { const float mx = fmaxf(e0[q], fmaxf(e1[q], e2[q])); float w0 = __expf(e0[q] - mx), w1 = __expf(e1[q] - mx), w2 = __expf(e2[q] - mx); const float inv = 1.f / (w0 + w1 + w2); w0 *= inv; w1 *= inv; w2 *= inv;
                    v4u w;
#pragma unroll
                    for (int e = 0; e < 4; ++e) {
                        const float lo = w0 * __uint_as_float(a0[q][e] << 16) + w1 * __uint_as_float(a1[q][e] << 16) + w2 * __uint_as_float(a2[q][e] << 16);
                        const float hh = w0 * __uint_as_float(a0[q][e] & 0xffff0000u) + w1 * __uint_as_float(a1[q][e] & 0xffff0000u) + w2 * __uint_as_float(a2[q][e] & 0xffff0000u);
                        w[e] = pk2(lo * __uint_as_float(gz[q][e] << 16), hh * __uint_as_float(gz[q][e] & 0xffff0000u)); }
                    if (ok[q]) __builtin_amdgcn_raw_buffer_store_b128(w, rsYm, (int)(((size_t)tok[q] * 1536 + 1024 + c8[q]) * 2), 0, 16); }
            }
            if (G == 256) { asm volatile("s_waitcnt vmcnt(0)" ::: "memory"); __syncthreads(); if (tid == 0) __hip_atomic_fetch_add(PC2 + 64 * (mj >> 2), 1u, __ATOMIC_RELAXED, __HIP_MEMORY_SCOPE_AGENT); }
        }
        if (BOTH(2) && G != 256) GRID_BAR();
    }
    if (IN(3)) {
        pg8::Gemm g{Y, WT_AB, NTOK, DM, 1536}; pg8::StaticOrder S; S.init(NTOK, DM, G, bx, 4);
        if (G == 256 && IN(2)) {
            pg8::Unit u2; if (S.next(0, u2)) {
                unsigned* pc2 = PC2 + 64 * u2.pm;
                if (wave == 0 && fresh_lane() == 0) { unsigned spins = 0; while (__hip_atomic_load(pc2, __ATOMIC_RELAXED, __HIP_MEMORY_SCOPE_AGENT) < 12u) { __builtin_amdgcn_s_sleep(2); if (++spins > (1u << 22)) break; }
                    __builtin_amdgcn_fence(__ATOMIC_ACQUIRE, "agent"); asm volatile("s_waitcnt vmcnt(0)" ::: "memory"); }
                __syncthreads(); } }
        pg8::EpiMerge2 E{SA, SB, MG, DM};
        pg8::gemm_phase<pg8::EpiMerge2, pg8::StaticOrder, true, true>((LAS unsigned char*)lds, g, S, E, wave);
        if (BOTH(3)) {
            pg8::Unit u3; const bool has = S.next(0, u3);
            if (G == 256 && has) {
                unsigned* pc3 = (unsigned*)(ws + WS_CTL) + 5120 + 64 * u3.pm;
                asm volatile("s_waitcnt vmcnt(0)" ::: "memory"); __syncthreads();
                if (wave == 0 && fresh_lane() == 0) {
                    __hip_atomic_fetch_add(pc3, 1u, __ATOMIC_RELAXED, __HIP_MEMORY_SCOPE_AGENT);
                    unsigned spins = 0; while (__hip_atomic_load(pc3, __ATOMIC_RELAXED, __HIP_MEMORY_SCOPE_AGENT) < 8u) { __builtin_amdgcn_s_sleep(2); if (++spins > (1u << 22)) break; }
                    __builtin_amdgcn_fence(__ATOMIC_ACQUIRE, "agent"); asm volatile("s_waitcnt vmcnt(0)" ::: "memory"); }
                __syncthreads();
            } else GRID_BAR();
        }
    }
    if (IN(4)) {
        pg8::Gemm g{MG, WT_O, NTOK, DM, DM}; pg8::StaticOrder S; S.init(NTOK, DM, G, bx, 4);
        pg8::EpiResidNorm E{x, args.out, DM, args.in[9], XB, PCNT, 8, EPS};
        if (G == 256) pg8::gemm_phase<pg8::EpiResidNorm, pg8::StaticOrder, false, true>((LAS unsigned char*)lds, g, S, E, wave);
    }
#undef IN
#undef BOTH
}


extern "C" void kernel_launch(void* const* d_in, const int* in_sizes, int n_in, void* d_out, int out_size, void* d_ws, size_t ws_size, hipStream_t stream) {
    static int grid = 0;
    if (grid == 0) {
        if (n_in != 10 || in_sizes[0] != NTOK * DM || out_size != NTOK * DM || ws_size < WS_END) { fprintf(stderr, "kernel_launch: unexpected shapes / workspace (%zu)\n", ws_size); grid = -1; return; }
        int dev = 0, cus = 0, per_cu = 0;
        if (hipGetDevice(&dev) != hipSuccess || hipDeviceGetAttribute(&cus, hipDeviceAttributeMultiprocessorCount, dev) != hipSuccess) { grid = -1; return; }
        if (hipFuncSetAttribute((const void*)mk_fwd, hipFuncAttributeMaxDynamicSharedMemorySize, LDS_BYTES) != hipSuccess) { fprintf(stderr, "kernel_launch: hipFuncSetAttribute failed\n"); grid = -1; return; }
        if (hipOccupancyMaxActiveBlocksPerMultiprocessor(&per_cu, (const void*)mk_fwd, NWAVES * 64, LDS_BYTES) != hipSuccess || per_cu < 1) { fprintf(stderr, "kernel_launch: occupancy query says %d\n", per_cu); grid = -1; return; }
        grid = cus;
    }
    if (grid < 0) return;
    if (hipMemsetAsync((char*)d_ws + WS_CTL, 0, 131072, stream) != hipSuccess) { fprintf(stderr, "kernel_launch: memset failed\n"); return; }
    Args a{};
    for (int i = 0; i < 10; ++i) a.in[i] = (const float*)d_in[i];
    a.out = (float*)d_out; a.ws = (unsigned char*)d_ws; a.ph_lo = 0; a.ph_hi = 5;
    void* kargs[] = {&a};
    hipError_t e = hipLaunchCooperativeKernel((const void*)mk_fwd, dim3(grid), dim3(NWAVES * 64), kargs, LDS_BYTES, stream);
    if (e != hipSuccess) fprintf(stderr, "kernel_launch: cooperative launch failed: %s (grid %d)\n", hipGetErrorString(e), grid);
}
```

Before: 505.2 us.

## Move more input-projection tiles and branch-A output to FP8, bf16 rotary tables, skewed scheduling

Moves most of the combined input projection to the FP8 scaled MFMA path, keeping only two bf16 column tiles, which run on a dedicated subset of workgroups under a skewed unit order. Branch-A attention output and its projection weights are also stored in FP8 (the Y pitch changes to bytes), and an FP8 copy of K is written in the epilogue for the dense attention. The rotary cos/sin tables become interleaved bf16, and the epilogue stores are repacked with permlane32 swaps into 128-bit writes. The change also drops the alternate K-loop variant and moves the merge hook earlier. Using FP8 in more places trades accuracy for less memory traffic and faster matrix math, and the attention 'bounded' check is tightened to account for the added error.

Result: faster. 438.7 us (-13.2%).

```diff
diff --git a/kernel.hip b/kernel.hip
--- a/kernel.hip
+++ b/kernel.hip
@@ -3,6 +3,10 @@
 #include <cstdint>
 #include <cmath>
 __device__ __forceinline__ int fresh_lane() { int l; asm volatile("v_mbcnt_lo_u32_b32 %0, -1, 0\n\tv_mbcnt_hi_u32_b32 %0, -1, %0" : "=v"(l)); return l; }
+constexpr int BF_T0 = 28, BF_NT = 2;
+constexpr float YA8_SCALE = 128.0f, WA8_SCALE = 64.0f;
+constexpr long K8_FROM_P = -94l * 1048576l;
+constexpr int YPITCH = 2048;
 namespace pg8 {
 #define PG8_LAS __attribute__((address_space(3)))
 typedef unsigned short bf16_t;
@@ -31,19 +35,24 @@
     __device__ __forceinline__ void a_ready(const Unit&) const {}
     __device__ __forceinline__ void done(const Unit&) const {}
 };
-
+struct SkewOrder { StaticOrder S; int nfull, nlast;
+    __device__ __forceinline__ bool next(int i, Unit& u) const { long L;
+        if (i < nfull) L = (long)i * S.G + S.c; else { if (S.c >= nlast) return false; L = (long)nfull * S.G + (long)(i - nfull) * nlast + S.c; }
+        if (L >= S.nwg) return false; S.unit_of((int)L, u); return true; }
+    __device__ __forceinline__ void a_ready(const Unit&) const {}
+    __device__ __forceinline__ void done(const Unit&) const {} };
 
 typedef float f32x2_cv __attribute__((ext_vector_type(2))); typedef __bf16 bf16x2_cv __attribute__((ext_vector_type(2)));
 __device__ __forceinline__ unsigned cvt_pk_bf16(float lo, float hi) { const f32x2_cv v = {lo, hi}; return __builtin_bit_cast(unsigned, __builtin_convertvector(v, bf16x2_cv)); }
 typedef float f32x2 __attribute__((ext_vector_type(2)));
 
 template <bool F8> struct EpiIn {
-    static constexpr bool PERM = false, AFTER_DRAIN = false, FP8 = F8, INIT_ACC = false; static constexpr int HOOK_T = -1;
+    static constexpr bool PERM = false, AFTER_DRAIN = false, FP8 = F8, INIT_ACC = false; static constexpr int HOOK_T = -1, TSW = 0;
     bf16_t* O; int ldc; const float* cosa; const float* sina; const float* cosp; const float* sinp; const float* qg; const float* kg; const float* bias; bf16_t* SA; bf16_t* SB; PG8_LAS float* red; float eps; float sc;
     __device__ __forceinline__ static unsigned long long pk4(const f32x4 v) { return (unsigned long long)cvt_pk_bf16(v[0], v[1]) | ((unsigned long long)cvt_pk_bf16(v[2], v[3]) << 32); }
     __device__ __forceinline__ void operator()(const f32x4 (&acc)[2][2][4][2], const Unit& u, int wr, int wc, int fr_, int fq_) const {
         (void)fr_; (void)fq_; const int ln_ = fresh_lane(), fr = ln_ & 15, fq = ln_ >> 4;
-        const int pn = F8 ? (u.pn < 14 ? u.pn : u.pn + 16) : u.pn + 14; const int row0 = u.pm * BM + wr * 64 + fr;
+        const int pn = F8 ? (u.pn < BF_T0 ? u.pn : u.pn + BF_NT) : u.pn + BF_T0; const int row0 = u.pm * BM + wr * 64 + fr;
         if (pn < 5) {
 #pragma unroll
             for (int ai = 0; ai < 2; ++ai)
@@ -55,7 +64,7 @@
                         ss += __shfl_xor(ss, 16); ss += __shfl_xor(ss, 32);
                         if (fq == 0) red[(ai * HALF + wr * 64 + m * 16 + fr) * 8 + bj * 4 + wc] = ss; }
             asm volatile("s_waitcnt lgkmcnt(0)" ::: "memory"); __builtin_amdgcn_s_barrier(); asm volatile("" ::: "memory");
-            const int half = wc >> 1, i0 = 16 * (wc & 1) + 4 * fq;
+            const int sg = ((fq & 1) << 1) | (fq >> 1), half = wc >> 1, i0 = 16 * (wc & 1) + 4 * sg;
             const float* g = (pn < 4) ? qg : kg;
             const float qs = (pn < 4) ? 0.12751743082459868f : 1.f;
             const f32x4 g0 = *(const f32x4*)(g + 64 * half + i0) * qs, g1 = *(const f32x4*)(g + 64 * half + 32 + i0) * qs;
@@ -63,26 +72,41 @@
             for (int ai = 0; ai < 2; ++ai)
 #pragma unroll
                 for (int m = 0; m < 4; ++m) { const int row = row0 + ai * HALF + m * 16, sq = row & 2047, pos = half ? (sq & 63) : (sq >> 6);
-                    const f32x4 c = *(const f32x4*)(cosa + pos * 32 + i0), sn = *(const f32x4*)(sina + pos * 32 + i0);
+                    const u32x4 cs_ = *(const u32x4*)((const bf16_t*)cosa + (size_t)(pos * 8 + (i0 >> 2)) * 8);
+                    const f32x4 c = {__uint_as_float(cs_[0] << 16), __uint_as_float(cs_[0] & 0xffff0000u), __uint_as_float(cs_[1] << 16), __uint_as_float(cs_[1] & 0xffff0000u)}, sn = {__uint_as_float(cs_[2] << 16), __uint_as_float(cs_[2] & 0xffff0000u), __uint_as_float(cs_[3] << 16), __uint_as_float(cs_[3] & 0xffff0000u)};
 #pragma unroll
                     for (int bj = 0; bj < 2; ++bj) { const f32x4 pr = *(const PG8_LAS f32x4*)(red + (ai * HALF + wr * 64 + m * 16 + fr) * 8 + bj * 4);
                         const float rs = rsqrtf(((pr[0] + pr[1]) + (pr[2] + pr[3])) * (1.f / 128.f) + eps);
                         const f32x4 y0 = (acc[ai][bj][m][0] * sc) * rs * g0, y1 = (acc[ai][bj][m][1] * sc) * rs * g1;
                         const f32x4 lo = y0 * c - y1 * sn, hi = y0 * sn + y1 * c;
                         bf16_t* p = O + (size_t)row * ldc + pn * BM + bj * HALF + 64 * half + i0;
-                        *(unsigned long long*)p = pk4(lo); *(unsigned long long*)(p + 32) = pk4(hi); } }
+                        {
+                            const unsigned long long l8 = pk4(lo), h8 = pk4(hi);
+                            const auto r0 = __builtin_amdgcn_permlane32_swap((unsigned)l8, (unsigned)h8, false, false), r1 = __builtin_amdgcn_permlane32_swap((unsigned)(l8 >> 32), (unsigned)(h8 >> 32), false, false);
+                            const u32x4 w = {r0[0], r1[0], r0[1], r1[1]};
+                            *(u32x4*)(fq < 2 ? p : p + 28) = w; }
+                        if (pn == 4) { int w0 = 0, w1 = 0;
+                            w0 = __builtin_amdgcn_cvt_pk_fp8_f32(lo[0] * 4.f, lo[1] * 4.f, w0, false); w0 = __builtin_amdgcn_cvt_pk_fp8_f32(lo[2] * 4.f, lo[3] * 4.f, w0, true);
+                            w1 = __builtin_amdgcn_cvt_pk_fp8_f32(hi[0] * 4.f, hi[1] * 4.f, w1, false); w1 = __builtin_amdgcn_cvt_pk_fp8_f32(hi[2] * 4.f, hi[3] * 4.f, w1, true);
+                            unsigned char* q8 = (unsigned char*)O + K8_FROM_P + (size_t)row * 256 + bj * HALF + 64 * half + i0;
+                            const auto rq = __builtin_amdgcn_permlane32_swap((unsigned)w0, (unsigned)w1, false, false);
+                            *(unsigned long long*)(fq < 2 ? q8 : q8 + 28) = (unsigned long long)rq[0] | ((unsigned long long)rq[1] << 32); } } }
         } else if (pn >= 10 && pn < 22 && wc == 0) {
-            const int i0 = 4 * fq;
+            const int i0 = 4 * (((fq & 1) << 1) | (fq >> 1));
 #pragma unroll
             for (int ai = 0; ai < 2; ++ai)
 #pragma unroll
                 for (int m = 0; m < 4; ++m) { const int row = row0 + ai * HALF + m * 16, sq = row & 2047;
-                    const f32x4 c = *(const f32x4*)(cosp + sq * 16 + i0), sn = *(const f32x4*)(sinp + sq * 16 + i0);
+                    const u32x4 cs_ = *(const u32x4*)((const bf16_t*)cosp + (size_t)(sq * 4 + (i0 >> 2)) * 8);
+                    const f32x4 c = {__uint_as_float(cs_[0] << 16), __uint_as_float(cs_[0] & 0xffff0000u), __uint_as_float(cs_[1] << 16), __uint_as_float(cs_[1] & 0xffff0000u)}, sn = {__uint_as_float(cs_[2] << 16), __uint_as_float(cs_[2] & 0xffff0000u), __uint_as_float(cs_[3] << 16), __uint_as_float(cs_[3] & 0xffff0000u)};
 #pragma unroll
                     for (int bj = 0; bj < 2; ++bj) { const f32x4 y0 = (acc[ai][bj][m][0] * sc), y1 = (acc[ai][bj][m][1] * sc);
                         const f32x4 lo = y0 * c - y1 * sn, hi = y0 * sn + y1 * c;
                         bf16_t* p = O + (size_t)row * ldc + pn * BM + bj * HALF + i0;
-                        *(unsigned long long*)p = pk4(lo); *(unsigned long long*)(p + 16) = pk4(hi); } }
+                        const unsigned long long l8 = pk4(lo), h8 = pk4(hi);
+                        const auto r0 = __builtin_amdgcn_permlane32_swap((unsigned)l8, (unsigned)h8, false, false), r1 = __builtin_amdgcn_permlane32_swap((unsigned)(l8 >> 32), (unsigned)(h8 >> 32), false, false);
+                        const u32x4 w = {r0[0], r1[0], r0[1], r1[1]};
+                        *(u32x4*)(fq < 2 ? p : p + 12) = w; } }
         } else if (pn >= 30) {
             const int gq = pn - 30;
             const float* bs = bias + gq * HALF + wc * 32 + 8 * fq;
@@ -96,7 +120,7 @@
 #pragma unroll
                     for (int e = 0; e < 4; ++e) { const float ea0 = 1.f + __builtin_amdgcn_exp2f(za0[e] * -1.4426950408889634f), ea1 = 1.f + __builtin_amdgcn_exp2f(za1[e] * -1.4426950408889634f);
                         const float eb0 = 1.f + __builtin_amdgcn_exp2f(zb0[e] * -1.4426950408889634f), eb1 = 1.f + __builtin_amdgcn_exp2f(zb1[e] * -1.4426950408889634f);
-                        rr[e] = eb0 * __builtin_amdgcn_rcpf(ea0); rr[4 + e] = eb1 * __builtin_amdgcn_rcpf(ea1); ss[e] = __builtin_amdgcn_rcpf(eb0); ss[4 + e] = __builtin_amdgcn_rcpf(eb1); }
+                        rr[e] = eb0 * __builtin_amdgcn_rcpf(ea0) * (1.0f / (YA8_SCALE * WA8_SCALE)); rr[4 + e] = eb1 * __builtin_amdgcn_rcpf(ea1) * (1.0f / (YA8_SCALE * WA8_SCALE));   ss[e] = __builtin_amdgcn_rcpf(eb0); ss[4 + e] = __builtin_amdgcn_rcpf(eb1); }
                     u32x4 w; w.x = cvt_pk_bf16(rr[0], rr[1]); w.y = cvt_pk_bf16(rr[2], rr[3]); w.z = cvt_pk_bf16(rr[4], rr[5]); w.w = cvt_pk_bf16(rr[6], rr[7]);
                     __builtin_nontemporal_store(w, (u32x4*)(SA + fo + (ai * 8 + m) * 512));
                     w.x = cvt_pk_bf16(ss[0], ss[1]); w.y = cvt_pk_bf16(ss[2], ss[3]); w.z = cvt_pk_bf16(ss[4], ss[5]); w.w = cvt_pk_bf16(ss[6], ss[7]);
@@ -119,7 +143,7 @@
     }
 };
 struct EpiMerge2 {
-    static constexpr bool PERM = false, AFTER_DRAIN = false, FP8 = false; static constexpr int HOOK_T = 16; static constexpr bool INIT_ACC = false;
+    static constexpr bool PERM = false, AFTER_DRAIN = false, FP8 = false; static constexpr int HOOK_T = 8, TSW = 8; static constexpr bool INIT_ACC = false;
     const bf16_t* SA; const bf16_t* SB; bf16_t* O; int ldc;
     __device__ __forceinline__ void mid(f32x4 (&acc)[2][2][4][2], const Unit& u, int wr, int wc, int fr, int fq) const {
         int lane = fq * 16 + fr; asm volatile("" : "+v"(lane));
@@ -149,7 +173,7 @@
     }
 };
 struct EpiResidNorm {
-    static constexpr bool PERM = false, AFTER_DRAIN = true, FP8 = false, INIT_ACC = true; static constexpr int HOOK_T = -1;
+    static constexpr bool PERM = false, AFTER_DRAIN = true, FP8 = false, INIT_ACC = true; static constexpr int HOOK_T = -1, TSW = 0;
     const float* base; float* out; int ldc; const float* gain; float* xb; unsigned* cnt; int ntn; float eps;
     __device__ __forceinline__ void init(f32x4 (&acc)[2][2][4][2], const Unit& u, int wr, int wc, int fr, int fq) const {
         const int row0 = u.pm * BM + wr * 64 + fr, col0 = u.pn * BM + wc * 32 + 4 * fq;
@@ -227,10 +251,13 @@
 #define PG8_LDA(dst, b, h) do { _Pragma("unroll") for (int m = 0; m < 4; ++m) _Pragma("unroll") for (int k = 0; k < 2; ++k) dst[m][k] = *(const PG8_LAS bf16x8*)(lds + PG8_SA(b, h) + aoff + m * 2048 + k * 1024); } while (0)
 #define PG8_LDB(dst, b, h) do { _Pragma("unroll") for (int n = 0; n < 2; ++n) _Pragma("unroll") for (int k = 0; k < 2; ++k) dst[n][k] = *(const PG8_LAS bf16x8*)(lds + PG8_SB(b, h) + boff + n * 2048 + k * 1024); } while (0)
 #define PG8_CAT(x, y) __builtin_shufflevector(__builtin_bit_cast(v4i_t, x), __builtin_bit_cast(v4i_t, y), 0, 1, 2, 3, 4, 5, 6, 7)
-#define PG8_MMA(ai, bj, At, Bt) do { __builtin_amdgcn_s_setprio(1); _Pragma("unroll") for (int m = 0; m < 4; ++m) _Pragma("unroll") for (int n = 0; n < 2; ++n) { \
-        if constexpr (Epi::FP8) acc[ai][bj][m][n] = __builtin_amdgcn_mfma_scale_f32_16x16x128_f8f6f4(PG8_CAT(Bt[n][0], Bt[n][1]), PG8_CAT(At[m][0], At[m][1]), acc[ai][bj][m][n], 0, 0, 0, 0x7f7f7f7f, 0, 0x7f7f7f7f); \
-        else { _Pragma("unroll") for (int k = 0; k < 2; ++k) acc[ai][bj][m][n] = __builtin_amdgcn_mfma_f32_16x16x32_bf16(Bt[n][k], At[m][k], acc[ai][bj][m][n], 0, 0, 0); } } \
+#define PG8_MMA8(ai, bj, At, Bt) do { __builtin_amdgcn_s_setprio(1); _Pragma("unroll") for (int m = 0; m < 4; ++m) _Pragma("unroll") for (int n = 0; n < 2; ++n) \
+        acc[ai][bj][m][n] = __builtin_amdgcn_mfma_scale_f32_16x16x128_f8f6f4(PG8_CAT(Bt[n][0], Bt[n][1]), PG8_CAT(At[m][0], At[m][1]), acc[ai][bj][m][n], 0, 0, 0, 0x7f7f7f7f, 0, 0x7f7f7f7f); \
         __builtin_amdgcn_s_setprio(0); } while (0)
+#define PG8_MMA16(ai, bj, At, Bt) do { __builtin_amdgcn_s_setprio(1); _Pragma("unroll") for (int m = 0; m < 4; ++m) _Pragma("unroll") for (int n = 0; n < 2; ++n) { \
+        _Pragma("unroll") for (int k = 0; k < 2; ++k) acc[ai][bj][m][n] = __builtin_amdgcn_mfma_f32_16x16x32_bf16(Bt[n][k], At[m][k], acc[ai][bj][m][n], 0, 0, 0); } \
+        __builtin_amdgcn_s_setprio(0); } while (0)
+#define PG8_MMA(ai, bj, At, Bt) do { if constexpr (Epi::FP8) PG8_MMA8(ai, bj, At, Bt); else PG8_MMA16(ai, bj, At, Bt); } while (0)
 #define PG8_WAIT_V(n) asm volatile("s_waitcnt vmcnt(" #n ")" ::: "memory")
 #define PG8_WAIT_L(n) asm volatile("s_waitcnt lgkmcnt(" #n ")" ::: "memory")
 #define PG8_BAR __builtin_amdgcn_s_barrier()
@@ -268,41 +295,33 @@
     for (;;) {
         const bool has_next = S.next(ui + 1, nxt);
         const unsigned nA = has_next ? (unsigned)nxt.pm * tstep : cA, nB = has_next ? (unsigned)nxt.pn * tstep : cB;
-        for (int t = 0; t < nt; t += 2) {
-            if constexpr (Epi::HOOK_T >= 0) { if (t == Epi::HOOK_T) E.mid(acc, cur, wr, wc, fr, fq); }
-            const bool last = (t == nt - 2);
-            const unsigned a1 = cA + (unsigned)(t + 1) * kstep;
-            const unsigned a2 = last ? nA : cA + (unsigned)(t + 2) * kstep, b2 = last ? nB : cB + (unsigned)(t + 2) * kstep;
-            const unsigned a3 = a2 + kstep, b3 = b2 + kstep;
-            if (last && has_next) S.a_ready(nxt);
-            if constexpr (SP2) {
-            PG8_LDB(B0, 0, 0); PG8_LDB(B1, 0, 1); PG8_SCHED; PG8_LDA(At, 0, 0); PG8_STAGE(PG8_SA(1, 1), a1 + hstep, voffA);
-            PG8_WAIT_V(8); PG8_WAIT_L(0); PG8_BAR; PG8_MMA(0, 0, At, B0); PG8_MMA(0, 1, At, B1); PG8_BAR; PG8_SCHED;
-            PG8_LDA(At, 0, 1); PG8_STAGE(PG8_SB(0, 0), b2, voffB); PG8_STAGE(PG8_SB(0, 1), b2 + hstep, voffB); PG8_STAGE(PG8_SA(0, 0), a2, voffA);
-            PG8_WAIT_V(8); PG8_WAIT_L(0); PG8_BAR; PG8_MMA(1, 0, At, B0); PG8_MMA(1, 1, At, B1); PG8_BAR; PG8_SCHED;
-            PG8_LDB(B0, 1, 0); PG8_LDB(B1, 1, 1); PG8_SCHED; PG8_LDA(At, 1, 0); PG8_STAGE(PG8_SA(0, 1), a2 + hstep, voffA);
-            PG8_WAIT_V(8); PG8_WAIT_L(0); PG8_BAR; PG8_MMA(0, 0, At, B0); PG8_MMA(0, 1, At, B1); PG8_BAR; PG8_SCHED;
-            PG8_LDA(At, 1, 1); PG8_STAGE(PG8_SB(1, 0), b3, voffB); PG8_STAGE(PG8_SB(1, 1), b3 + hstep, voffB); PG8_STAGE(PG8_SA(1, 0), a3, voffA);
-            PG8_WAIT_V(8); PG8_WAIT_L(0); PG8_BAR; PG8_MMA(1, 0, At, B0); PG8_MMA(1, 1, At, B1); PG8_BAR; PG8_SCHED;
-            } else {
-            PG8_LDB(B0, 0, 0); PG8_SCHED; PG8_LDA(At, 0, 0); PG8_STAGE(PG8_SA(1, 1), a1 + hstep, voffA);
-            PG8_WAIT_L(8); PG8_BAR; PG8_WAIT_L(0); PG8_MMA(0, 0, At, B0); PG8_BAR; PG8_SCHED;
-            PG8_LDB(B1, 0, 1); PG8_STAGE(PG8_SB(0, 0), b2, voffB);
-            PG8_BAR; PG8_WAIT_L(0); PG8_MMA(0, 1, At, B1); PG8_BAR;
-            PG8_LDA(At, 0, 1); PG8_STAGE(PG8_SA(0, 0), a2, voffA);
-            PG8_BAR; PG8_WAIT_L(0); PG8_MMA(1, 0, At, B0); PG8_BAR; PG8_SCHED;
-            PG8_STAGE(PG8_SB(0, 1), b2 + hstep, voffB);
-            PG8_WAIT_V(6); PG8_BAR; PG8_MMA(1, 1, At, B1); PG8_BAR;
-            PG8_LDB(B0, 1, 0); PG8_SCHED; PG8_LDA(At, 1, 0); PG8_STAGE(PG8_SA(0, 1), a2 + hstep, voffA);
-            PG8_WAIT_L(8); PG8_BAR; PG8_WAIT_L(0); PG8_MMA(0, 0, At, B0); PG8_BAR; PG8_SCHED;
-            PG8_LDB(B1, 1, 1); PG8_STAGE(PG8_SB(1, 0), b3, voffB);
-            PG8_BAR; PG8_WAIT_L(0); PG8_MMA(0, 1, At, B1); PG8_BAR;
-            PG8_LDA(At, 1, 1); PG8_STAGE(PG8_SA(1, 0), a3, voffA);
-            PG8_BAR; PG8_WAIT_L(0); PG8_MMA(1, 0, At, B0); PG8_BAR; PG8_SCHED;
-            PG8_STAGE(PG8_SB(1, 1), b3 + hstep, voffB);
-            PG8_WAIT_V(6); PG8_BAR; PG8_MMA(1, 1, At, B1); PG8_BAR;
-            }
+        static_assert(SP2, "only the two-super-phase K-loop is kept");
+#define PG8_SP2_ITER(MMA) do { \
+            PG8_LDB(B0, 0, 0); PG8_LDB(B1, 0, 1); PG8_SCHED; PG8_LDA(At, 0, 0); PG8_STAGE(PG8_SA(1, 1), a1 + hstep, voffA); \
+            PG8_WAIT_V(8); PG8_WAIT_L(0); PG8_BAR; MMA(0, 0, At, B0); MMA(0, 1, At, B1); PG8_BAR; PG8_SCHED; \
+            PG8_LDA(At, 0, 1); PG8_STAGE(PG8_SB(0, 0), b2, voffB); PG8_STAGE(PG8_SB(0, 1), b2 + hstep, voffB); PG8_STAGE(PG8_SA(0, 0), a2, voffA); \
+            PG8_WAIT_V(8); PG8_WAIT_L(0); PG8_BAR; MMA(1, 0, At, B0); MMA(1, 1, At, B1); PG8_BAR; PG8_SCHED; \
+            PG8_LDB(B0, 1, 0); PG8_LDB(B1, 1, 1); PG8_SCHED; PG8_LDA(At, 1, 0); PG8_STAGE(PG8_SA(0, 1), a2 + hstep, voffA); \
+            PG8_WAIT_V(8); PG8_WAIT_L(0); PG8_BAR; MMA(0, 0, At, B0); MMA(0, 1, At, B1); PG8_BAR; PG8_SCHED; \
+            PG8_LDA(At, 1, 1); PG8_STAGE(PG8_SB(1, 0), b3, voffB); PG8_STAGE(PG8_SB(1, 1), b3 + hstep, voffB); PG8_STAGE(PG8_SA(1, 0), a3, voffA); \
+            PG8_WAIT_V(8); PG8_WAIT_L(0); PG8_BAR; MMA(1, 0, At, B0); MMA(1, 1, At, B1); PG8_BAR; PG8_SCHED; } while (0)
+#define PG8_KLOOP(T0, T1, MMA, HOOKED) _Pragma("nounroll") for (int t = (T0); t < (T1); t += 2) { \
+            if constexpr (HOOKED) { if (t == Epi::HOOK_T) E.mid(acc, cur, wr, wc, fr, fq); } \
+            const bool last = (t == nt - 2); \
+            const unsigned a1 = cA + (unsigned)(t + 1) * kstep;                                        \
+            const unsigned a2 = last ? nA : cA + (unsigned)(t + 2) * kstep, b2 = last ? nB : cB + (unsigned)(t + 2) * kstep;     \
+            const unsigned a3 = a2 + kstep, b3 = b2 + kstep;                                         \
+            if (last && has_next) S.a_ready(nxt); \
+            PG8_SP2_ITER(MMA); }
+        if constexpr (Epi::TSW > 0) {
+            int tsw_ = Epi::TSW; asm volatile("" : "+s"(tsw_));
+            PG8_KLOOP(0, tsw_, PG8_MMA8, false)
+            PG8_KLOOP(tsw_, nt, PG8_MMA16, true)
+        } else {
+            PG8_KLOOP(0, nt, PG8_MMA, (Epi::HOOK_T >= 0))
         }
+#undef PG8_KLOOP
+#undef PG8_SP2_ITER
         if constexpr (ALIGN_EPI) { if (wr == 0) PG8_BAR; }
         if constexpr (!Epi::AFTER_DRAIN) { E(acc, cur, wr, wc, fr, fq); S.done(cur); }
         if (!has_next) break;
@@ -327,6 +346,8 @@
 #undef PG8_LDA
 #undef PG8_LDB
 #undef PG8_MMA
+#undef PG8_MMA8
+#undef PG8_MMA16
 #undef PG8_CAT
 #undef PG8_WAIT_V
 #undef PG8_WAIT_L
@@ -432,54 +453,107 @@
   pv_one<0>(o[0], vb, pa0, pa1, pa2, pa3); pv_one<1>(o[1], vb, pa0, pa1, pa2, pa3); pv_one<2>(o[2], vb, pa0, pa1, pa2, pa3); pv_one<3>(o[3], vb, pa0, pa1, pa2, pa3);
 }
 
+typedef int v8i_a __attribute__((ext_vector_type(8)));
+#define KSWZ8(row, byte) ((row) * 128 + (((((byte) >> 4) ^ (((row) >> 1) & 7))) << 4) + ((byte) & 15))
+__device__ __forceinline__ int f8x4(unsigned a, unsigned b, float sc) { int w = 0;
+  w = __builtin_amdgcn_cvt_pk_fp8_f32(__uint_as_float(a << 16) * sc, __uint_as_float(a & 0xffff0000u) * sc, w, false);
+  w = __builtin_amdgcn_cvt_pk_fp8_f32(__uint_as_float(b << 16) * sc, __uint_as_float(b & 0xffff0000u) * sc, w, true); return w; }
+__device__ __forceinline__ void qkt8(f32x16& p0, f32x16& p1, const char* Ks, const v8i_a* qf, int r32, int hi) {
+  p0 = f32x16{}; p1 = f32x16{};
+  const int sw = (r32 >> 1) & 7;
+#pragma unroll
+  for (int kb = 0; kb < 2; ++kb) { const int c0 = 4 * kb + 2 * hi;
+    const char* r0 = Ks + r32 * 128; const char* r1 = r0 + 32 * 128;
+    const u32x4 x0 = *reinterpret_cast<const u32x4*>(r0 + ((c0 ^ sw) << 4)), x1 = *reinterpret_cast<const u32x4*>(r0 + (((c0 + 1) ^ sw) << 4));
+    const u32x4 y0 = *reinterpret_cast<const u32x4*>(r1 + ((c0 ^ sw) << 4)), y1 = *reinterpret_cast<const u32x4*>(r1 + (((c0 + 1) ^ sw) << 4));
+    const v8i_a a0 = {(int)x0[0], (int)x0[1], (int)x0[2], (int)x0[3], (int)x1[0], (int)x1[1], (int)x1[2], (int)x1[3]};
+    const v8i_a a1 = {(int)y0[0], (int)y0[1], (int)y0[2], (int)y0[3], (int)y1[0], (int)y1[1], (int)y1[2], (int)y1[3]};
+    p0 = __builtin_amdgcn_mfma_scale_f32_32x32x64_f8f6f4(a0, qf[kb], p0, 0, 0, 0, 0x7d7d7d7d, 0, 0x7c7c7c7c);
+    p1 = __builtin_amdgcn_mfma_scale_f32_32x32x64_f8f6f4(a1, qf[kb], p1, 0, 0, 0, 0x7d7d7d7d, 0, 0x7c7c7c7c); }
+}
+__device__ __forceinline__ void pv_half_f(f32x16* o, int vb, bf16x8 pa0, bf16x8 pa1, bf16x8 pa2, bf16x8 pa3, f32x16& p, float& l_reg, bf16x8& o0, bf16x8& o1) {
+  pv_one<0>(o[0], vb, pa0, pa1, pa2, pa3);
+#pragma unroll
+  for (int r = 0; r < 4; ++r) p[r] = __builtin_amdgcn_exp2f(p[r]);
+  pv_one<1>(o[1], vb, pa0, pa1, pa2, pa3);
+#pragma unroll
+  for (int r = 4; r < 8; ++r) p[r] = __builtin_amdgcn_exp2f(p[r]);
+  pv_one<2>(o[2], vb, pa0, pa1, pa2, pa3);
+#pragma unroll
+  for (int r = 8; r < 12; ++r) p[r] = __builtin_amdgcn_exp2f(p[r]);
+  pv_one<3>(o[3], vb, pa0, pa1, pa2, pa3);
+#pragma unroll
+  for (int r = 12; r < 16; ++r) p[r] = __builtin_amdgcn_exp2f(p[r]);
+  float ps = 0;
+#pragma unroll
+  for (int r = 0; r < 16; ++r) ps += p[r];
+  l_reg += ps;
+#define PK4(P, BASE, OUT) do { unsigned a0 = cvtpk(P[BASE + 0], P[BASE + 1]), a1 = cvtpk(P[BASE + 2], P[BASE + 3]);   \
+    unsigned b0 = cvtpk(P[BASE + 4], P[BASE + 5]), b1 = cvtpk(P[BASE + 6], P[BASE + 7]);                              \
+    auto r0 = __builtin_amdgcn_permlane32_swap(a0, b0, false, false); auto r1 = __builtin_amdgcn_permlane32_swap(a1, b1, false, false); \
+    u32x4 w = {r0[0], r1[0], r0[1], r1[1]}; OUT = *reinterpret_cast<bf16x8*>(&w); } while (0)
+  PK4(p, 0, o0); PK4(p, 8, o1);
+#undef PK4
+}
 template <bool FAST> __device__ __forceinline__ void attn_dense_body(const bf16* __restrict__ Qb, const bf16* __restrict__ Kh, const bf16* __restrict__ Vh,
-                                                const bf16* __restrict__ Gb, bf16* __restrict__ Yb, int seq, char* lds, const int wave_) {
+                                                const bf16* __restrict__ Gb, bf16* __restrict__ Yb, const unsigned char* __restrict__ K8h, int seq, char* lds, const int wave_) {
   using TQ = bf16; using St = Stage<bf16>; using SQ = Stage<TQ>;
-  constexpr int SDEPTH = FAST ? 2 : 2;
+  constexpr int SDEPTH = FAST ? 2 : 1;
   const int wid = wave_, lane = fresh_lane(), tid = wid * 64 + lane, r32 = lane & 31, hi = lane >> 5;
   bf16* V_lds = (bf16*)lds; bf16* K_lds = (bf16*)(lds + 2 * SHM_V);
   float* ws = (float*)(lds + 2 * SHM_V + 2 * SHM_K) + wid * 64; float* li_l = ws; float* al_l = ws + 32;
   float m_reg = -1e30f, l_reg = 0; f32x16 o[4] = {}; bf16x8 qr[8];
+  v8i_a qf[2];
+  if constexpr (FAST) {
+    const TQ* Qf = Qb + (long)(wid * QBLK + r32) * LDQ + hi * 32;
+#pragma unroll
+    for (int kb = 0; kb < 2; ++kb) { const u32x4 x0 = *(const u32x4*)(Qf + 64 * kb), x1 = *(const u32x4*)(Qf + 64 * kb + 8), x2 = *(const u32x4*)(Qf + 64 * kb + 16), x3 = *(const u32x4*)(Qf + 64 * kb + 24);
+      qf[kb] = v8i_a{f8x4(x0[0], x0[1], 8.f), f8x4(x0[2], x0[3], 8.f), f8x4(x1[0], x1[1], 8.f), f8x4(x1[2], x1[3], 8.f), f8x4(x2[0], x2[1], 8.f), f8x4(x2[2], x2[3], 8.f), f8x4(x3[0], x3[1], 8.f), f8x4(x3[2], x3[3], 8.f)}; }
+  } else {
   const TQ* Qw = Qb + (long)(wid * QBLK + r32) * LDQ + hi * 8;
 #pragma unroll
   for (int d0 = 0; d0 < 8; ++d0) qr[d0] = SQ::tobf(SQ::ld8(Qw + d0 * 16));
+  }
+#define QKT(P0, P1, KP) do { if constexpr (FAST) qkt8(P0, P1, (const char*)(KP), qf, r32, hi); else qkt(P0, P1, (KP), qr, r32, hi); } while (0)
   const int sr = tid >> 4, sc = (tid & 15) * 8, vst0 = v_st(sr, sc), vst1 = v_st(32 + sr, sc);
   const unsigned toff = (unsigned)(sr * LDK + sc);
   const int vb0 = (int)(uintptr_t)V_lds + v_rd_base(lane);
-  struct { typename St::T vs0, vs1, ks0, ks1; } sr_[SDEPTH];
+  struct { typename St::T vs0, vs1, ks0, ks1; u32x4 k8; } sr_[SDEPTH];
 #define SLOAD(i, k0) do { const bf16* vb_ = Vh + (long)(k0) * LDK; const bf16* kb_ = Kh + (long)(k0) * LDK; \
     sr_[i].vs0 = St::ld8(vb_ + toff); sr_[i].vs1 = St::ld8(vb_ + 32 * LDK + toff); \
-    sr_[i].ks0 = St::ld8(kb_ + toff); sr_[i].ks1 = St::ld8(kb_ + 32 * LDK + toff); } while (0)
+    if constexpr (FAST) sr_[i].k8 = *(const u32x4*)(K8h + (long)((k0) + (tid >> 3)) * 256 + (tid & 7) * 16); else { \
+    sr_[i].ks0 = St::ld8(kb_ + toff); sr_[i].ks1 = St::ld8(kb_ + 32 * LDK + toff); } } while (0)
 #define SWRITE(b, i) do { *(bf16x8*)((char*)V_lds + (b) * SHM_V + vst0) = St::tobf(sr_[i].vs0);          \
     *(bf16x8*)((char*)V_lds + (b) * SHM_V + vst1) = St::tobf(sr_[i].vs1); int kc = sc * 2;               \
+    if constexpr (FAST) { *(u32x4*)((char*)K_lds + (b) * SHM_K + KSWZ8(tid >> 3, (tid & 7) * 16)) = sr_[i].k8; } else {                                          \
     *(bf16x8*)((char*)K_lds + (b) * SHM_K + KSWZ(sr, kc)) = St::tobf(sr_[i].ks0);                       \
-    *(bf16x8*)((char*)K_lds + (b) * SHM_K + KSWZ(32 + sr, kc)) = St::tobf(sr_[i].ks1); } while (0)
-#define SWAIT() do { if constexpr (SDEPTH == 2) asm volatile("s_waitcnt vmcnt(4)" ::: "memory"); else asm volatile("s_waitcnt vmcnt(0)" ::: "memory"); } while (0)
+    *(bf16x8*)((char*)K_lds + (b) * SHM_K + KSWZ(32 + sr, kc)) = St::tobf(sr_[i].ks1); } } while (0)
+#define SWAIT() do { if constexpr (SDEPTH == 2) { if constexpr (FAST) asm volatile("s_waitcnt vmcnt(3)" ::: "memory"); else asm volatile("s_waitcnt vmcnt(4)" ::: "memory"); } else asm volatile("s_waitcnt vmcnt(0)" ::: "memory"); } while (0)
 #define RESC(a) do { if (__any((a) < 1.f)) { if (hi == 0) al_l[r32] = (a); asm volatile("s_waitcnt lgkmcnt(0)" ::: "memory"); \
     for (int d = 0; d < 4; ++d) for (int r = 0; r < 16; ++r) o[d][r] *= al_l[crow(r, hi)]; } } while (0)
   f32x16 pA0, pA1, pB0, pB1; float mnA, mnB, alA, alB; bf16x8 pa0, pa1, pa2, pa3, na0, na1; const int NT = seq / KVBLK;
   constexpr int SE = 0, SO = SDEPTH - 1;
   SLOAD(SE, 0); asm volatile("s_waitcnt vmcnt(0)" ::: "memory"); SWRITE(0, SE); __syncthreads();
-  qkt(pA0, pA1, K_lds, qr, r32, hi); if constexpr (FAST) half_f(pA0, l_reg, na0, na1); else partialSM<true>(pA0, pA1, m_reg, mnA, alA);
+  QKT(pA0, pA1, K_lds); if constexpr (FAST) half_f(pA0, l_reg, na0, na1); else partialSM<true>(pA0, pA1, m_reg, mnA, alA);
   SLOAD(SO, KVBLK); if constexpr (SDEPTH == 2) { if (2 < NT) SLOAD(SE, 2 * KVBLK); }
   SWAIT(); SWRITE(1, SO); __syncthreads();
   for (int j = 1; j + 1 < NT; j += 2) {
-    SBAR(); qkt(pB0, pB1, (bf16*)((char*)K_lds + SHM_K), qr, r32, hi);
+    SBAR(); QKT(pB0, pB1, (bf16*)((char*)K_lds + SHM_K));
     if constexpr (FAST) { pa0 = na0; pa1 = na1; half_f(pA1, l_reg, pa2, pa3); } else finishSM(pA0, pA1, alA, l_reg, pa0, pa1, pa2, pa3); SBAR();
     SLOAD(SO, (j + SDEPTH) * KVBLK); SBAR();
-    pv_d0(o, vb0, pa0, pa1, pa2, pa3); if constexpr (FAST) half_f(pB0, l_reg, na0, na1); else partialSM<true>(pB0, pB1, m_reg, mnB, alB);
+    if constexpr (FAST) pv_half_f(o, vb0, pa0, pa1, pa2, pa3, pB0, l_reg, na0, na1); else { pv_d0(o, vb0, pa0, pa1, pa2, pa3); partialSM<true>(pB0, pB1, m_reg, mnB, alB); }
     __syncthreads(); SWAIT(); SWRITE(0, SE);
     if constexpr (!FAST) RESC(alB); __syncthreads();
-    SBAR(); qkt(pA0, pA1, K_lds, qr, r32, hi);
+    SBAR(); QKT(pA0, pA1, K_lds);
     if constexpr (FAST) { pa0 = na0; pa1 = na1; half_f(pB1, l_reg, pa2, pa3); } else finishSM(pB0, pB1, alB, l_reg, pa0, pa1, pa2, pa3); SBAR();
     if (SDEPTH == 1 || j + 3 < NT) SLOAD(SE, (j + 1 + SDEPTH) * KVBLK); SBAR();
-    pv_d0(o, vb0 + (int)SHM_V, pa0, pa1, pa2, pa3); if constexpr (FAST) half_f(pA0, l_reg, na0, na1); else partialSM<true>(pA0, pA1, m_reg, mnA, alA);
+    if constexpr (FAST) pv_half_f(o, vb0 + (int)SHM_V, pa0, pa1, pa2, pa3, pA0, l_reg, na0, na1); else { pv_d0(o, vb0 + (int)SHM_V, pa0, pa1, pa2, pa3); partialSM<true>(pA0, pA1, m_reg, mnA, alA); }
     __syncthreads(); SWAIT(); SWRITE(1, SO);
     if constexpr (!FAST) RESC(alA); __syncthreads();
   }
-  SBAR(); qkt(pB0, pB1, (bf16*)((char*)K_lds + SHM_K), qr, r32, hi);
+  SBAR(); QKT(pB0, pB1, (bf16*)((char*)K_lds + SHM_K));
   if constexpr (FAST) { pa0 = na0; pa1 = na1; half_f(pA1, l_reg, pa2, pa3); } else finishSM(pA0, pA1, alA, l_reg, pa0, pa1, pa2, pa3); SBAR();
-  pv_d0(o, vb0, pa0, pa1, pa2, pa3); if constexpr (FAST) half_f(pB0, l_reg, na0, na1); else partialSM<true>(pB0, pB1, m_reg, mnB, alB);
+  if constexpr (FAST) pv_half_f(o, vb0, pa0, pa1, pa2, pa3, pB0, l_reg, na0, na1); else { pv_d0(o, vb0, pa0, pa1, pa2, pa3); partialSM<true>(pB0, pB1, m_reg, mnB, alB); }
   __syncthreads(); if constexpr (!FAST) RESC(alB);
   if constexpr (FAST) { pa0 = na0; pa1 = na1; half_f(pB1, l_reg, pa2, pa3); } else finishSM(pB0, pB1, alB, l_reg, pa0, pa1, pa2, pa3); SBAR();
   pv_d0(o, vb0 + (int)SHM_V, pa0, pa1, pa2, pa3);
@@ -496,7 +570,7 @@
       for (int d0 = 0; d0 < 4; ++d0) stg[orow * 128 + d0 * 32 + r32] = o[d0][r] * rli[r]; }
     asm volatile("s_waitcnt lgkmcnt(0)" ::: "memory");
     const int ch = lane & 15, rb = lane >> 4;
-    const bf16* Gw = Gb + (long)(wid * QBLK + rb) * LDQ + ch * 8; const int yoff = ((wid * QBLK + rb) * LDY + ch * 8) * 2;
+    const bf16* Gw = Gb + (long)(wid * QBLK + rb) * LDQ + ch * 8; const int yoff = (wid * QBLK + rb) * YPITCH + ch * 8;
     bf16* Yq = Yb; asm volatile("" : "+s"(Yq));
     const __amdgpu_buffer_rsrc_t rsY = __builtin_amdgcn_make_buffer_rsrc((void*)Yq, 0, 0x40000000, 0x00020000);
     u32x4 gq[8];
@@ -504,14 +578,16 @@
     for (int i = 0; i < 8; ++i) gq[i] = *(const u32x4*)(Gw + (long)(4 * i) * LDQ);
 #pragma unroll
     for (int i = 0; i < 8; ++i) { const float* sp = stg + (4 * i + rb) * 128 + ch * 8;
-      const f32x4_ a = *(const f32x4_*)sp, b = *(const f32x4_*)(sp + 4); u32x4 w;
-      w[0] = cvtpk(a[0] * __uint_as_float(gq[i][0] << 16), a[1] * __uint_as_float(gq[i][0] & 0xffff0000u));
-      w[1] = cvtpk(a[2] * __uint_as_float(gq[i][1] << 16), a[3] * __uint_as_float(gq[i][1] & 0xffff0000u));
-      w[2] = cvtpk(b[0] * __uint_as_float(gq[i][2] << 16), b[1] * __uint_as_float(gq[i][2] & 0xffff0000u));
-      w[3] = cvtpk(b[2] * __uint_as_float(gq[i][3] << 16), b[3] * __uint_as_float(gq[i][3] & 0xffff0000u));
-      __builtin_amdgcn_raw_buffer_store_b128(w, rsY, yoff + (4 * i) * LDY * 2, 0, 16); } }
+      const f32x4_ a = *(const f32x4_*)sp * YA8_SCALE, b = *(const f32x4_*)(sp + 4) * YA8_SCALE; int w0 = 0, w1 = 0;
+      w0 = __builtin_amdgcn_cvt_pk_fp8_f32(a[0] * __uint_as_float(gq[i][0] << 16), a[1] * __uint_as_float(gq[i][0] & 0xffff0000u), w0, false);
+      w0 = __builtin_amdgcn_cvt_pk_fp8_f32(a[2] * __uint_as_float(gq[i][1] << 16), a[3] * __uint_as_float(gq[i][1] & 0xffff0000u), w0, true);
+      w1 = __builtin_amdgcn_cvt_pk_fp8_f32(b[0] * __uint_as_float(gq[i][2] << 16), b[1] * __uint_as_float(gq[i][2] & 0xffff0000u), w1, false);
+      w1 = __builtin_amdgcn_cvt_pk_fp8_f32(b[2] * __uint_as_float(gq[i][3] << 16), b[3] * __uint_as_float(gq[i][3] & 0xffff0000u), w1, true);
+      typedef unsigned u32x2_ __attribute__((ext_vector_type(2))); const u32x2_ w = {(unsigned)w0, (unsigned)w1};
+      __builtin_amdgcn_raw_buffer_store_b64(w, rsY, yoff + (4 * i) * YPITCH, 0, 16); } }
   __syncthreads();
 #undef SLOAD
+#undef QKT
 #undef SWRITE
 #undef SWAIT
 #undef RESC
@@ -608,18 +684,20 @@
 constexpr size_t MiB = 1u << 20;
 constexpr int PITCH = 7680;
 constexpr size_t WS_CTL = 0, WS_TAB = 1 * MiB, WS_XB = 1 * MiB + 512 * 1024, WS_WTIN = 2 * MiB, WS_WTAB = 48 * MiB, WS_WTO = 54 * MiB, WS_HB = 64 * MiB, WS_P = 96 * MiB, WS_Y = 216 * MiB, WS_OG = 240 * MiB, WS_LSE = 264 * MiB,
-                 WS_SA = 266 * MiB, WS_SB = 298 * MiB, WS_H8 = 330 * MiB, WS_WTZ8 = 346 * MiB, WS_END = 361 * MiB;
+                 WS_SA = 266 * MiB, WS_SB = 298 * MiB, WS_H8 = 330 * MiB, WS_WTZ8 = 346 * MiB, WS_END = 368 * MiB;
 
 #define LAS __attribute__((address_space(3)))
 typedef float f32x4 __attribute__((ext_vector_type(4)));
 typedef unsigned v4u __attribute__((ext_vector_type(4)));
 constexpr int NWAVES = 8;
+static_assert((long)WS_WTIN - (long)WS_P == K8_FROM_P, "K8_FROM_P");
 constexpr int LDS_BYTES = 147456;
 
 __device__ __forceinline__ float bf2f(bf16_t h) { return __uint_as_float(((unsigned)h) << 16); }
 __device__ __forceinline__ unsigned f2bf_u(float f) { unsigned u = __float_as_uint(f); return (u + 0x7fffu + ((u >> 16) & 1u)) >> 16; }
 __device__ __forceinline__ bf16_t f2bf(float f) { return (bf16_t)f2bf_u(f); }
 __device__ __forceinline__ unsigned pk2(float lo, float hi) { return f2bf_u(lo) | (f2bf_u(hi) << 16); }
+__device__ __forceinline__ bf16_t f2bf16(float f) { const unsigned u = __float_as_uint(f); return (bf16_t)((u + 0x7fffu + ((u >> 16) & 1u)) >> 16); }
 __device__ __forceinline__ float wave_sum(float v) {
 #pragma unroll
     for (int o = 1; o < 64; o <<= 1) v += __shfl_xor(v, o);
@@ -631,8 +709,9 @@
     const int gen = 128 * bj + 32 * wc + 8 * fq + 4 * n + j;
     if (kind == 0) return p;
     if (kind == 1) return gen;
-    if (kind == 2) return 128 * bj + 64 * (wc >> 1) + 32 * n + 16 * (wc & 1) + 4 * fq + j;
-    return wc == 0 ? p : gen;
+    const int sg = ((fq & 1) << 1) | (fq >> 1);
+    if (kind == 2) return 128 * bj + 64 * (wc >> 1) + 32 * n + 16 * (wc & 1) + 4 * sg + j;
+    return wc == 0 ? 128 * bj + 16 * n + 4 * sg + j : gen;
 }
 __device__ __forceinline__ int kind_in(int pn) { return pn < 5 ? 2 : ((pn >= 10 && pn < 22) ? 3 : 1); }
 
@@ -642,7 +721,7 @@
     const int np = n0 + 4 * (lane & 7), pn = np >> 8;
     const int kind = t.kindsel < 0 ? kind_in(pn) : t.kindsel;
     const int pq = np & 255;
-    const int scol = (t.wt8 != nullptr && pn >= 30) ? (pq < 128 ? 7680 : 9728) + 128 * (pn - 30) + colmap(1, pq & 127) : (pn << 8) + colmap(kind, pq);
+    const int scol = (t.wt8 != nullptr && t.n8 != 1 && pn >= 30) ? (pq < 128 ? 7680 : 9728) + 128 * (pn - 30) + colmap(1, pq & 127) : (pn << 8) + colmap(kind, pq);
     const float* src = t.W + (size_t)(k0 + (lane >> 3)) * t.N + scol;
 #pragma unroll
     for (int i = 0; i < 8; ++i) v[i] = __builtin_nontemporal_load((const f32x4*)(src + (size_t)(8 * i) * t.N));
@@ -654,8 +733,8 @@
       for (int i = 0; i < 8; ++i) { d[i * 264 + 0] = v[i][0]; d[i * 264 + 1] = v[i][1]; d[i * 264 + 2] = v[i][2]; d[i * 264 + 3] = v[i][3]; } }
     asm volatile("s_waitcnt lgkmcnt(0)" ::: "memory");
     const int c = lane & 7;
-    const int pn_ = n0 >> 8; const bool is8 = t.wt8 != nullptr && (n0 >= t.n8 || pn_ < 14);
-    const int n8row = n0 >= t.n8 ? n0 - t.n8 + 14 * 256 : n0;
+    const int pn_ = n0 >> 8; const bool is8 = t.wt8 != nullptr && (t.n8 == 1 || pn_ < BF_T0 || pn_ >= BF_T0 + BF_NT);
+    const int n8row = (t.n8 == 1 || pn_ < BF_T0) ? n0 : n0 - BF_NT * 256;
     if (is8) {
 #pragma unroll
         for (int j = 0; j < 4; ++j) { const int n = (lane >> 3) + 8 * j; const LAS float* sp = scr + (8 * c) * 33 + n;
@@ -793,7 +872,7 @@
     bf16_t* WT_IN = (bf16_t*)(ws + WS_WTIN); bf16_t* HB = (bf16_t*)(ws + WS_HB); bf16_t* P = (bf16_t*)(ws + WS_P);
     float* COSA = (float*)(ws + WS_TAB); float* SINA = COSA + 2048; float* COSP = COSA + 4096; float* SINP = COSP + 32768;
     bf16_t* OG = (bf16_t*)(ws + WS_OG); float* LSE = (float*)(ws + WS_LSE); unsigned* CTL = (unsigned*)(ws + WS_CTL) + 4096;
-    bf16_t* WT_AB = (bf16_t*)(ws + WS_WTAB); bf16_t* WT_O = (bf16_t*)(ws + WS_WTO); bf16_t* Y = (bf16_t*)(ws + WS_Y); bf16_t* MG = HB; unsigned char* H8 = ws + WS_H8; unsigned char* WTZ8 = ws + WS_WTZ8; bf16_t* SA = (bf16_t*)(ws + WS_SA); bf16_t* SB = (bf16_t*)(ws + WS_SB); float* XB = (float*)(ws + WS_XB); unsigned* PCNT = (unsigned*)(ws + WS_CTL) + 8192; unsigned* PC2 = (unsigned*)(ws + WS_CTL) + 10240;
+    bf16_t* WT_AB = (bf16_t*)(ws + WS_WTAB); bf16_t* WT_O = (bf16_t*)(ws + WS_WTO); bf16_t* Y = (bf16_t*)(ws + WS_Y); bf16_t* MG = HB; unsigned char* H8 = ws + WS_H8; unsigned char* WTZ8 = ws + WS_WTZ8; unsigned char* K8 = ws + WS_WTIN;   bf16_t* SA = (bf16_t*)(ws + WS_SA); bf16_t* SB = (bf16_t*)(ws + WS_SB); float* XB = (float*)(ws + WS_XB); unsigned* PCNT = (unsigned*)(ws + WS_CTL) + 8192; unsigned* PC2 = (unsigned*)(ws + WS_CTL) + 10240;
     const int lo = args.ph_lo, hi = args.ph_hi;
     volatile LAS unsigned* MISC = (volatile LAS unsigned*)((LAS unsigned char*)lds + 131072 + 320);
     if (threadIdx.x < 32) MISC[threadIdx.x] = 0u;
@@ -808,34 +887,38 @@
         constexpr int I_IN = (DM / 64) * (NC / 32);
         { const TrSrc t{w_in, NC, WT_IN, DM, 0, -1, WTZ8, 7680}; tr_matrix(t, I_IN, gw, NGW, lane, scr); }
         for (int i = bx * (NWAVES * 64) + tid; i < 2048 + 32768; i += G * NWAVES * 64) {
-            if (i < 2048) { const int pos = i >> 5, fi = i & 31; const float a = (float)pos * (1.0f / powf(10000.0f, (float)fi / 32.0f)); COSA[i] = cosf(a); SINA[i] = sinf(a); }
-            else { const int k = i - 2048, pos = k >> 4, fi = k & 15; const float a = (float)pos * (1.0f / powf(500000.0f, (float)fi / 16.0f)); COSP[k] = cosf(a); SINP[k] = sinf(a); }
+            if (i < 2048) { const int pos = i >> 5, fi = i & 31; const float a = (float)pos * (1.0f / powf(10000.0f, (float)fi / 32.0f)); { bf16_t* e = (bf16_t*)COSA + (size_t)(pos * 8 + (fi >> 2)) * 8 + (fi & 3); e[0] = f2bf16(cosf(a)); e[4] = f2bf16(sinf(a)); } }
+            else { const int k = i - 2048, pos = k >> 4, fi = k & 15; const float a = (float)pos * (1.0f / powf(500000.0f, (float)fi / 16.0f)); { bf16_t* e = (bf16_t*)COSP + (size_t)(pos * 4 + (fi >> 2)) * 8 + (fi & 3); e[0] = f2bf16(cosf(a)); e[4] = f2bf16(sinf(a)); } }
         }
         rms_rows(x, ng, HB, H8, gw, NGW, NTOK, lane);
         if (BOTH(0)) GRID_BAR();
     }
     if (IN(1)) { TID_LANE
         const float dsc = 1.0f / (H8_SCALE * W8_SCALE);
-        {
-            pg8::Gemm g{HB, WT_IN + (size_t)14 * 256 * DM, NTOK, 16 * 256, DM}; pg8::StaticOrder S; S.init(NTOK, 16 * 256, G, bx, 8);
+        const bool skew = (G == 256 && BF_NT == 2);
+        if constexpr (BF_NT > 0) {
+            pg8::Gemm g{HB, WT_IN + (size_t)BF_T0 * 256 * DM, NTOK, BF_NT * 256, DM}; pg8::StaticOrder S;
+            if (skew) S.init(NTOK, BF_NT * 256, 64, bx - 192, 4); else S.init(NTOK, BF_NT * 256, G, bx, 8);
             pg8::EpiIn<false> E{P, PITCH, COSA, SINA, COSP, SINP, args.in[3], args.in[4], args.in[5], SA, SB, (LAS float*)((LAS unsigned char*)lds + 131072 + 1024), EPS, 1.0f};
-            pg8::gemm_phase<pg8::EpiIn<false>, pg8::StaticOrder, true, true>((LAS unsigned char*)lds, g, S, E, wave);
+            if (!skew || bx >= 192) pg8::gemm_phase<pg8::EpiIn<false>, pg8::StaticOrder, true, true>((LAS unsigned char*)lds, g, S, E, wave);
         }
         {
-            pg8::Gemm g8{(const bf16_t*)H8, (const bf16_t*)WTZ8, NTOK, 30 * 256, DM / 2}; pg8::StaticOrder S8; S8.init(NTOK, 30 * 256, G, bx, 4);
+            pg8::Gemm g8{(const bf16_t*)H8, (const bf16_t*)WTZ8, NTOK, (46 - BF_NT) * 256, DM / 2}; pg8::StaticOrder S8; S8.init(NTOK, (46 - BF_NT) * 256, G, bx, 4);
             pg8::EpiIn<true> E8{P, PITCH, COSA, SINA, COSP, SINP, args.in[3], args.in[4], args.in[5], SA, SB, (LAS float*)((LAS unsigned char*)lds + 131072 + 1024), EPS, dsc};
-            pg8::gemm_phase<pg8::EpiIn<true>, pg8::StaticOrder, true, true>((LAS unsigned char*)lds, g8, S8, E8, wave);
+            const pg8::SkewOrder K8{S8, skew ? 4 : (1 << 20), skew ? 192 : G};
+            pg8::gemm_phase<pg8::EpiIn<true>, pg8::SkewOrder, true, true>((LAS unsigned char*)lds, g8, K8, E8, wave);
         }
-        const int nheavy = ((NTOK / 256) * 30) % G;
+        const int nheavy = ((NTOK / 256) * (46 - BF_NT)) % G;
         {
-            const int first = nheavy > 0 ? nheavy : 0, nidle = G - first;
+            const int first = skew ? 0 : (nheavy > 0 ? nheavy : 0), nidle = G - first;
             if (bx >= first) {
                 LAS float* scr = (LAS float*)((LAS unsigned char*)lds + wave * 16384);
                 const int gw2 = (bx - first) * NWAVES + wave, NGW2 = nidle * NWAVES;
+                const int ln2 = fresh_lane();
                 constexpr int I_A = (1024 / 64) * (DM / 32), I_B = (512 / 64) * (DM / 32), I_O = (DM / 64) * (DM / 32);
-                { const TrSrc t{args.in[6], DM, WT_AB, 1536, 0, 1, nullptr, 0}; tr_matrix(t, I_A, gw2, NGW2, lane, scr); }
-                { const TrSrc t{args.in[7], DM, WT_AB, 1536, 1024, 1, nullptr, 0}; tr_matrix(t, I_B, gw2, NGW2, lane, scr); }
-                { const TrSrc t{args.in[8], DM, WT_O, DM, 0, 0, nullptr, 0}; tr_matrix(t, I_O, gw2, NGW2, lane, scr); }
+                { const TrSrc t{args.in[6], DM, WT_AB, YPITCH, 0, 1, (unsigned char*)WT_AB, 1}; tr_matrix(t, I_A, gw2, NGW2, ln2, scr); }
+                { const TrSrc t{args.in[7], DM, WT_AB, YPITCH / 2, 512, 1, nullptr, 0}; tr_matrix(t, I_B, gw2, NGW2, ln2, scr); }
+                { const TrSrc t{args.in[8], DM, WT_O, DM, 0, 0, nullptr, 0}; tr_matrix(t, I_O, gw2, NGW2, ln2, scr); }
             }
         }
         if (BOTH(1)) GRID_BAR();
@@ -845,7 +928,7 @@
         { const int gl_ = fresh_lane(); const float* gqp = args.in[3]; const float* gkp = args.in[4]; gmq = fmaxf(fabsf(gqp[gl_]), fabsf(gqp[gl_ + 64])); gmk = fmaxf(fabsf(gkp[gl_]), fabsf(gkp[gl_ + 64]));
 #pragma unroll
           for (int o = 32; o > 0; o >>= 1) { gmq = fmaxf(gmq, __shfl_xor(gmq, o)); gmk = fmaxf(gmk, __shfl_xor(gmk, o)); } }
-        const bool bounded = __builtin_amdgcn_readfirstlane((16.33f * 1.02f * gmq * gmk <= 60.f) ? 1 : 0) != 0;
+        const bool bounded = __builtin_amdgcn_readfirstlane((16.33f * 1.14f * gmq * gmk <= 60.f && gmq <= 32.f && gmk <= 8.f) ? 1 : 0) != 0;
         for (int u = bx; u < 384; u += G) {
             const int blk = u & 7, h = (u >> 3) & 3, b = (u >> 5) & 3, g = u >> 7;
             att::attn_band_unit(P, OG, LSE, g, b, h, blk, C_QB, C_KB, C_VB, SEQ, NTOK, (char*)lds, wave);
@@ -856,9 +939,9 @@
             const int pair = u & 7, inner = u >> 3, b = pair >> 1, hkv = pair & 1, hq = hkv * 4 + (inner >> 3), qb = inner & 7;
             const size_t row0 = (size_t)b * SEQ + qb * 256;
             if (bounded) att::attn_dense_body<true>(P + row0 * PITCH + C_QA + hq * 128, P + (size_t)b * SEQ * PITCH + C_KA + hkv * 128, P + (size_t)b * SEQ * PITCH + C_VA + hkv * 128,
-                                 P + row0 * PITCH + C_GA + hq * 128, Y + row0 * 1536 + hq * 128, SEQ, (char*)lds, wave);
+                                 P + row0 * PITCH + C_GA + hq * 128, (bf16_t*)((unsigned char*)Y + row0 * YPITCH + hq * 128), K8 + (size_t)b * SEQ * 256 + hkv * 128, SEQ, (char*)lds, wave);
             else att::attn_dense_body<false>(P + row0 * PITCH + C_QA + hq * 128, P + (size_t)b * SEQ * PITCH + C_KA + hkv * 128, P + (size_t)b * SEQ * PITCH + C_VA + hkv * 128,
-                                 P + row0 * PITCH + C_GA + hq * 128, Y + row0 * 1536 + hq * 128, SEQ, (char*)lds, wave);
+                                 P + row0 * PITCH + C_GA + hq * 128, (bf16_t*)((unsigned char*)Y + row0 * YPITCH + hq * 128), K8 + (size_t)b * SEQ * 256 + hkv * 128, SEQ, (char*)lds, wave);
             if (G == 256) { asm volatile("s_waitcnt vmcnt(0)" ::: "memory"); __syncthreads();
                 if (wave == 0 && fresh_lane() == 0) __hip_atomic_fetch_add(PC2 + 64 * (b * 8 + qb), 1u, __ATOMIC_RELAXED, __HIP_MEMORY_SCOPE_AGENT); }
         }
@@ -869,7 +952,7 @@
                 __builtin_amdgcn_fence(__ATOMIC_ACQUIRE, "agent"); asm volatile("s_waitcnt vmcnt(0)" ::: "memory"); }
             __syncthreads();
             const int mj = bx - mfirst, mbase = (G == 256) ? (256 * (mj >> 2) + 64 * (mj & 3)) * 64 : mj * (NWAVES * 64), mend = (G == 256) ? mbase + 64 * 64 : NTOK * 64, mstep = (G == 256) ? NWAVES * 64 : nmerge * NWAVES * 64;
-            const __amdgpu_buffer_rsrc_t rsYm = __builtin_amdgcn_make_buffer_rsrc((void*)Y, 0, NTOK * 1536 * 2, 0x00020000);
+            const __amdgpu_buffer_rsrc_t rsYm = __builtin_amdgcn_make_buffer_rsrc((void*)Y, 0, NTOK * YPITCH, 0x00020000);
             for (int c0 = mbase + tid; c0 < mend; c0 += 2 * mstep) {
                 v4u a0[2], a1[2], a2[2], gz[2]; float e0[2], e1[2], e2[2]; int tok[2], c8[2]; bool ok[2];
 #pragma unroll
@@ -885,14 +968,14 @@
                         const float lo = w0 * __uint_as_float(a0[q][e] << 16) + w1 * __uint_as_float(a1[q][e] << 16) + w2 * __uint_as_float(a2[q][e] << 16);
                         const float hh = w0 * __uint_as_float(a0[q][e] & 0xffff0000u) + w1 * __uint_as_float(a1[q][e] & 0xffff0000u) + w2 * __uint_as_float(a2[q][e] & 0xffff0000u);
                         w[e] = pk2(lo * __uint_as_float(gz[q][e] << 16), hh * __uint_as_float(gz[q][e] & 0xffff0000u)); }
-                    if (ok[q]) __builtin_amdgcn_raw_buffer_store_b128(w, rsYm, (int)(((size_t)tok[q] * 1536 + 1024 + c8[q]) * 2), 0, 16); }
+                    if (ok[q]) __builtin_amdgcn_raw_buffer_store_b128(w, rsYm, (int)((size_t)tok[q] * YPITCH + 1024 + c8[q] * 2), 0, 16); }
             }
             if (G == 256) { asm volatile("s_waitcnt vmcnt(0)" ::: "memory"); __syncthreads(); if (tid == 0) __hip_atomic_fetch_add(PC2 + 64 * (mj >> 2), 1u, __ATOMIC_RELAXED, __HIP_MEMORY_SCOPE_AGENT); }
         }
         if (BOTH(2) && G != 256) GRID_BAR();
     }
     if (IN(3)) {
-        pg8::Gemm g{Y, WT_AB, NTOK, DM, 1536}; pg8::StaticOrder S; S.init(NTOK, DM, G, bx, 4);
+        pg8::Gemm g{Y, WT_AB, NTOK, DM, YPITCH / 2}; pg8::StaticOrder S; S.init(NTOK, DM, G, bx, 4);
         if (G == 256 && IN(2)) {
             pg8::Unit u2; if (S.next(0, u2)) {
                 unsigned* pc2 = PC2 + 64 * u2.pm;
```
